# Kernel optimization log

Measured on AMD Instinct MI355X. Metric: run time of the kernel, lower is better.

The kernel has to match this reference:

```python
"""Hybrid chunk-causal streaming-encoder trunk: DEPTH layers, each with parallel head groups.

Inputs: x (BATCH, SEQ, D_MODEL) float32, mem (BATCH, N_MEM, D_MODEL) float32, and per-layer
parameters stacked on a leading DEPTH axis. Output: (BATCH, SEQ, D_MODEL).
Per layer:
  x += 0.5 * SwiGLU_a(RMSNorm(x))                                  (macaron half-step, before mixing)
  h  = RMSNorm(x); one combined projection h @ W_in split into column groups for
       [retention | RG-LRU | GLA | HGRN2]; outputs concatenated -> W_out; x += that
  x += CrossAttn(RMSNorm(x), RMSNorm(mem))                          (4 heads, 256 memory tokens)
  x += 0.5 * SwiGLU_b(RMSNorm(x))                                  (macaron half-step, after mixing)
Final RMSNorm.
Chunk-causality (CHUNK frames): retention and GLA read their whole chunk plus all earlier frames;
RG-LRU and HGRN2 are strictly forward-in-time recurrences.
"""
import jax, jax.numpy as jnp
from jax import lax
import numpy as np

D_MODEL = 1024
BATCH = 16
SEQ = 4096
DEPTH = 4

CHUNK = 64
N_MEM = 256
N_GROUPS = 4
GROUP = D_MODEL // N_GROUPS
RET_HEADS = 4
RET_HD = GROUP // RET_HEADS
ROPE_BASE = 10000.0
LRU_WIDTH = GROUP
LRU_BLOCKS = 4
LRU_BD = LRU_WIDTH // LRU_BLOCKS
CONV_W = 4
LRU_C = 8.0
GLA_HEADS = 4
GLA_DK = GROUP // 2
GLA_DV = GROUP
GLA_RANK = 16
GLA_TAU = 16.0
HGRN_HEADS = 4
XA_HEADS = 4
XA_HD = D_MODEL // XA_HEADS
D_FF = 2816
EPS = 1e-6
IN_SPLITS = (GROUP, GROUP, GROUP, GROUP,
             LRU_WIDTH, LRU_WIDTH,
             GLA_DK, GLA_DK, GLA_DV, GLA_RANK, GLA_DV,
             GROUP, GROUP, GROUP, GROUP)
D_IN = 8 * GROUP + 2 * LRU_WIDTH + 2 * GLA_DK + 2 * GLA_DV + GLA_RANK


def rms_norm(x, g):
    xf = x.astype(jnp.float32)
    y = xf * lax.rsqrt(jnp.mean(xf * xf, axis=-1, keepdims=True) + EPS)
    return (y * g.astype(jnp.float32)).astype(x.dtype)


def head_norm(o):
    of = o.astype(jnp.float32)
    mu = jnp.mean(of, axis=-1, keepdims=True)
    var = jnp.mean(jnp.square(of - mu), axis=-1, keepdims=True)
    return ((of - mu) * lax.rsqrt(var + EPS)).astype(o.dtype)


def swiglu(x, w_gu, w_down):
    g, u = jnp.split(x @ w_gu, 2, axis=-1)
    return (jax.nn.silu(g) * u) @ w_down


def to_heads(t, n_heads):
    b, s, _ = t.shape
    return t.reshape(b, s, n_heads, -1).transpose(0, 2, 1, 3)


def from_heads(t):
    b, h, s, d = t.shape
    return t.transpose(0, 2, 1, 3).reshape(b, s, h * d)


def rope(t, cos, sin):
    t1, t2 = jnp.split(t, 2, axis=-1)
    return jnp.concatenate([t1 * cos - t2 * sin, t1 * sin + t2 * cos], axis=-1)


def chunk_gated_linear_attn(q, k, v, log_f, causal_in_chunk):
    """Chunkwise form of S_t = diag(f_t) S_{t-1} + k_t^T v_t, o_t = q_t S_t.
    q, k: (B,H,S,dk); v: (B,H,S,dv); log_f: (B,H,S,dk) <= 0.
    Inside a chunk, frames j,m interact with decay prod of f between them, exp(-|b_j - b_m|)
    (b = within-chunk cumulative log decay); if causal_in_chunk, only m <= j.
    Earlier chunks are read through the carried state. Returns (B,H,S,dv)."""
    b_, h_, s_, dk = q.shape
    dv = v.shape[-1]
    nc = s_ // CHUNK

    def to_chunks(t):
        return jnp.moveaxis(t.reshape(b_, h_, nc, CHUNK, t.shape[-1]), 2, 0)

    pos = jnp.arange(CHUNK)
    if causal_in_chunk:
        mask = pos[:, None] >= pos[None, :]
    else:
        mask = jnp.ones((CHUNK, CHUNK), dtype=bool)

    def step(state, inp):
        qc, kc, vc, gc = (t.astype(jnp.float32) for t in inp)
        cum = jnp.cumsum(gc, axis=2)
        decay = jnp.exp(-jnp.abs(cum[:, :, :, None, :] - cum[:, :, None, :, :]))
        decay = jnp.where(mask[None, None, :, :, None], decay, 0.0)
        scores = jnp.einsum("bhjd,bhmd,bhjmd->bhjm", qc, kc, decay)
        out = (jnp.einsum("bhjm,bhme->bhje", scores, vc)
               + jnp.einsum("bhjd,bhde->bhje", qc * jnp.exp(cum), state))
        last = cum[:, :, -1, :]
        state = (jnp.exp(last)[..., None] * state
                 + jnp.einsum("bhmd,bhme->bhde", kc * jnp.exp(last[:, :, None, :] - cum), vc))
        return state, out

    state0 = jnp.zeros((b_, h_, dk, dv), jnp.float32)
    _, out = lax.scan(step, state0, (to_chunks(q), to_chunks(k), to_chunks(v), to_chunks(log_f)))
    return jnp.moveaxis(out, 0, 2).reshape(b_, h_, s_, dv).astype(v.dtype)


def retention_group(q, k, v, g, cos, sin):
    qh = rope(to_heads(q, RET_HEADS), cos, sin)
    kh = rope(to_heads(k, RET_HEADS), cos, sin) * (RET_HD ** -0.5)
    vh = to_heads(v, RET_HEADS)
    log_gamma = jnp.log1p(-jnp.exp2(-5.0 - jnp.arange(RET_HEADS, dtype=jnp.float32)))
    log_f = jnp.broadcast_to(log_gamma[None, :, None, None], qh.shape)
    o = chunk_gated_linear_attn(qh, kh, vh, log_f, causal_in_chunk=False)
    return jax.nn.silu(g) * from_heads(head_norm(o))


def rglru_group(xb, gate, conv_w, conv_b, wa, ba, wx, bx, lam):
    b_, s_, w_ = xb.shape
    xc = lax.conv_general_dilated(xb, conv_w[:, None, :], window_strides=(1,),
                                  padding=[(CONV_W - 1, 0)],
                                  dimension_numbers=("NWC", "WIO", "NWC"),
                                  feature_group_count=w_) + conv_b
    xblk = xc.reshape(b_, s_, LRU_BLOCKS, LRU_BD)
    r = jax.nn.sigmoid(jnp.einsum("bsnd,nde->bsne", xblk, wa).reshape(b_, s_, w_) + ba)
    i = jax.nn.sigmoid(jnp.einsum("bsnd,nde->bsne", xblk, wx).reshape(b_, s_, w_) + bx)
    log_a = (LRU_C * r.astype(jnp.float32)) * jax.nn.log_sigmoid(lam.astype(jnp.float32))
    a = jnp.exp(log_a)
    u = jnp.sqrt(-jnp.expm1(2.0 * log_a)) * (i * xc).astype(jnp.float32)

    def combine(left, right):
        a1, b1 = left
        a2, b2 = right
        return a1 * a2, a2 * b1 + b2

    _, h = lax.associative_scan(combine, (a, u), axis=1)
    return h.astype(xb.dtype) * jax.nn.gelu(gate)


def gla_group(q, k, v, a_lr, g, w_a2, b_a):
    qh = to_heads(q, GLA_HEADS) * ((GLA_DK // GLA_HEADS) ** -0.5)
    kh = to_heads(k, GLA_HEADS)
    vh = to_heads(v, GLA_HEADS)
    a_pre = (a_lr @ w_a2 + b_a).astype(jnp.float32)
    log_f = to_heads(jax.nn.log_sigmoid(a_pre) / GLA_TAU, GLA_HEADS)
    o = chunk_gated_linear_attn(qh, kh, vh, log_f, causal_in_chunk=False)
    return jax.nn.silu(g) * from_heads(head_norm(o))


def hgrn2_group(q, f_pre, i, g, lb):
    fp = f_pre.astype(jnp.float32)
    lbf = lb.astype(jnp.float32)
    log_f = jnp.logaddexp(jnp.log(lbf), jnp.log1p(-lbf) + jax.nn.log_sigmoid(fp))
    k = ((1.0 - lbf) * jax.nn.sigmoid(-fp)).astype(q.dtype)
    qh = to_heads(jax.nn.silu(q), HGRN_HEADS)
    o = chunk_gated_linear_attn(qh, to_heads(k, HGRN_HEADS), to_heads(i, HGRN_HEADS),
                                to_heads(log_f, HGRN_HEADS), causal_in_chunk=True)
    return jax.nn.silu(g) * from_heads(head_norm(o))


def cross_attention(h, m, wq, wkv, wo):
    qh = to_heads(h @ wq, XA_HEADS)
    k, v = jnp.split(m @ wkv, 2, axis=-1)
    kh = to_heads(k, XA_HEADS)
    vh = to_heads(v, XA_HEADS)
    s = jnp.einsum("bhqd,bhkd->bhqk", qh, kh).astype(jnp.float32) * (XA_HD ** -0.5)
    p = jax.nn.softmax(s, axis=-1).astype(vh.dtype)
    return from_heads(jnp.einsum("bhqk,bhkd->bhqd", p, vh)) @ wo


def setup_inputs(seed: int = 0) -> dict:
    key = jax.random.key(seed)
    ks = iter(jax.random.split(key, 64))
    L = DEPTH

    def nrm(shape, fan_in):
        return jax.random.normal(next(ks), shape, jnp.float32) * (fan_in ** -0.5)

    def gain(shape):
        return 1.0 + 0.02 * jax.random.normal(next(ks), shape, jnp.float32)

    def small(shape):
        return 0.01 * jax.random.normal(next(ks), shape, jnp.float32)

    x = jax.random.normal(next(ks), (BATCH, SEQ, D_MODEL), jnp.float32)
    mem = jax.random.normal(next(ks), (BATCH, N_MEM, D_MODEL), jnp.float32)
    u = jax.random.uniform(next(ks), (L, LRU_WIDTH), jnp.float32, minval=0.9, maxval=0.999)
    s = u ** (1.0 / LRU_C)
    lru_lambda = jnp.log(s) - jnp.log1p(-s)
    return {
        "x": x,
        "mem": mem,
        "ffn1_norm": gain((L, D_MODEL)),
        "ffn1_w_gu": nrm((L, D_MODEL, 2 * D_FF), D_MODEL),
        "ffn1_w_down": nrm((L, D_FF, D_MODEL), D_FF),
        "mix_norm": gain((L, D_MODEL)),
        "w_in": nrm((L, D_MODEL, D_IN), D_MODEL),
        "w_out": nrm((L, N_GROUPS * GROUP, D_MODEL), N_GROUPS * GROUP),
        "lru_conv_w": nrm((L, CONV_W, LRU_WIDTH), CONV_W),
        "lru_conv_b": small((L, LRU_WIDTH)),
        "lru_wa": nrm((L, LRU_BLOCKS, LRU_BD, LRU_BD), LRU_BD),
        "lru_ba": small((L, LRU_WIDTH)),
        "lru_wx": nrm((L, LRU_BLOCKS, LRU_BD, LRU_BD), LRU_BD),
        "lru_bx": small((L, LRU_WIDTH)),
        "lru_lambda": lru_lambda,
        "gla_w_a2": nrm((L, GLA_RANK, GLA_DK), GLA_RANK),
        "gla_b_a": small((L, GLA_DK)),
        "hgrn_lb_logits": 0.1 * jax.random.normal(next(ks), (L, GROUP), jnp.float32),
        "xattn_norm": gain((L, D_MODEL)),
        "mem_norm": gain((L, D_MODEL)),
        "xattn_wq": nrm((L, D_MODEL, D_MODEL), D_MODEL),
        "xattn_wkv": nrm((L, D_MODEL, 2 * D_MODEL), D_MODEL),
        "xattn_wo": nrm((L, D_MODEL, D_MODEL), D_MODEL),
        "ffn2_norm": gain((L, D_MODEL)),
        "ffn2_w_gu": nrm((L, D_MODEL, 2 * D_FF), D_MODEL),
        "ffn2_w_down": nrm((L, D_FF, D_MODEL), D_FF),
        "final_norm": gain((D_MODEL,)),
    }


def reference(x, mem, ffn1_norm, ffn1_w_gu, ffn1_w_down, mix_norm, w_in, w_out,
              lru_conv_w, lru_conv_b, lru_wa, lru_ba, lru_wx, lru_bx, lru_lambda,
              gla_w_a2, gla_b_a, hgrn_lb_logits, xattn_norm, mem_norm,
              xattn_wq, xattn_wkv, xattn_wo, ffn2_norm, ffn2_w_gu, ffn2_w_down, final_norm):
    seq = x.shape[1]
    inv_freq = ROPE_BASE ** (-jnp.arange(RET_HD // 2, dtype=jnp.float32) / (RET_HD // 2))
    ang = jnp.arange(seq, dtype=jnp.float32)[:, None] * inv_freq[None, :]
    cos = jnp.cos(ang).astype(x.dtype)
    sin = jnp.sin(ang).astype(x.dtype)
    lb_cum = jnp.cumsum(jax.nn.softmax(hgrn_lb_logits.astype(jnp.float32), axis=0), axis=0)
    lb_all = lb_cum - lb_cum[0:1]
    split_at = [int(c) for c in np.cumsum(IN_SPLITS)[:-1]]

    for l in range(DEPTH):
        x = x + 0.5 * swiglu(rms_norm(x, ffn1_norm[l]), ffn1_w_gu[l], ffn1_w_down[l])
        h = rms_norm(x, mix_norm[l])
        (rq, rk, rv, rg, lx, lg, gq, gk, gv, ga, gg, hq, hf, hi, hg) = jnp.split(h @ w_in[l], split_at, axis=-1)
        y = jnp.concatenate([
            retention_group(rq, rk, rv, rg, cos, sin),
            rglru_group(lx, lg, lru_conv_w[l], lru_conv_b[l], lru_wa[l], lru_ba[l],
                        lru_wx[l], lru_bx[l], lru_lambda[l]),
            gla_group(gq, gk, gv, ga, gg, gla_w_a2[l], gla_b_a[l]),
            hgrn2_group(hq, hf, hi, hg, lb_all[l]),
        ], axis=-1)
        x = x + y @ w_out[l]
        x = x + cross_attention(rms_norm(x, xattn_norm[l]), rms_norm(mem, mem_norm[l]),
                                xattn_wq[l], xattn_wkv[l], xattn_wo[l])
        x = x + 0.5 * swiglu(rms_norm(x, ffn2_norm[l]), ffn2_w_gu[l], ffn2_w_down[l])
    return rms_norm(x, final_norm)
```

## Files before the change

### kernel.hip

```cpp
#include <hip/hip_runtime.h>
#include <hip/hip_cooperative_groups.h>
#include <cstdio>
#include <cstdint>
#include <cmath>
namespace cg = cooperative_groups;

#ifndef REP_MIX
#define REP_MIX 1
#endif
#ifndef REP_PREP
#define REP_PREP 1
#endif
#ifndef REP_SYNC
#define REP_SYNC 1
#endif
#ifndef REP_GSWI
#define REP_GSWI 1
#endif
#ifndef REP_NORM
#define REP_NORM 1
#endif
#ifndef MK_ONE_LAUNCH
#define MK_ONE_LAUNCH 1
#endif

#define LAS __attribute__((address_space(3)))
typedef unsigned short bf16_t;
typedef short bf16x8 __attribute__((ext_vector_type(8)));
typedef float f32x4 __attribute__((ext_vector_type(4)));
typedef unsigned u32x4 __attribute__((ext_vector_type(4)));
typedef unsigned u32x2 __attribute__((ext_vector_type(2)));

constexpr int TT = 65536, DM = 1024, FF = 2816, DIN = 3344, DINP = 3584, NL = 4, SEQ = 4096;
constexpr float EPS = 1e-6f;
constexpr size_t MiB = 1u << 20;
constexpr size_t WS_ROPE = 1 * MiB;
constexpr size_t WS_W = 2 * MiB, LAYER_W = 50 * MiB;
constexpr size_t W_GU1 = 0, W_D1 = 11 * MiB, W_IN = W_D1 + 5632 * 1024, W_OUT = W_IN + 7 * MiB, W_Q = W_OUT + 2 * MiB, W_KV = W_Q + 2 * MiB,
                 W_O = W_KV + 4 * MiB, W_GU2 = W_O + 2 * MiB, W_D2 = W_GU2 + 11 * MiB;
static_assert(W_D2 + 5632 * 1024 == LAYER_W, "weight map");
constexpr size_t WS_MEMN = 202 * MiB;
constexpr size_t WS_KV = 234 * MiB;
constexpr size_t WS_HN = 298 * MiB;
constexpr size_t WS_PROJ = 426 * MiB;
constexpr size_t WS_XM = WS_PROJ + 128 * MiB;
constexpr size_t WS_XN = WS_PROJ + 160 * MiB;
constexpr size_t WS_END = 874 * MiB;

struct Params {
    const float* in[27];
    float* out; unsigned char* ws;
    float inv_freq[32];
    int lo, hi;
};


constexpr int LDS_BYTES = 147456;
constexpr int PARAM_OFF = LDS_BYTES - 1024;
struct Ctx {
    LAS unsigned char* lds;
    __device__ __forceinline__ unsigned long long q(int i) const { const LAS unsigned* pw = (const LAS unsigned*)(lds + PARAM_OFF) + 2 * i;
        const unsigned lo = __builtin_amdgcn_readfirstlane(pw[0]), hi = __builtin_amdgcn_readfirstlane(pw[1]); return ((unsigned long long)hi << 32) | lo; }
    __device__ __forceinline__ const float* in(int i) const { return (const float*)q(i); }
    __device__ __forceinline__ float* out() const { return (float*)q(27); }
    __device__ __forceinline__ unsigned char* ws() const { return (unsigned char*)q(28); }
    __device__ __forceinline__ float invf(int d) const { return ((const LAS float*)(lds + PARAM_OFF))[58 + d]; }
    __device__ __forceinline__ int lo() const { return __builtin_amdgcn_readfirstlane(((const LAS int*)(lds + PARAM_OFF))[90]); }
    __device__ __forceinline__ int hi() const { return __builtin_amdgcn_readfirstlane(((const LAS int*)(lds + PARAM_OFF))[91]); }
};
static_assert(sizeof(Params) == 368, "Params layout");

__device__ __forceinline__ int opaque_tid() { int t = threadIdx.x; asm volatile("" : "+v"(t)); return t; }
__device__ __forceinline__ unsigned f2bf(float f) { unsigned u = __float_as_uint(f); return (u + 0x7fffu + ((u >> 16) & 1u)) >> 16; }
__device__ __forceinline__ unsigned pk2(float lo, float hi) { return f2bf(lo) | (f2bf(hi) << 16); }
__device__ __forceinline__ float bflo(unsigned w) { return __uint_as_float(w << 16); }
__device__ __forceinline__ float bfhi(unsigned w) { return __uint_as_float(w & 0xffff0000u); }
__device__ __forceinline__ float sigmoidf_(float x) { return 1.0f / (1.0f + __expf(-x)); }
__device__ __forceinline__ float siluf_(float x) { return x / (1.0f + __expf(-x)); }
__device__ __forceinline__ float wave_sum(float v) {
#pragma unroll
    for (int o = 1; o < 64; o <<= 1) v += __shfl_xor(v, o);
    return v;
}

namespace pg8 {
constexpr int BM = 256, BK = 64, HALF = 128, HTB = HALF * BK * 2, STAGE_BYTES = 8 * HTB, NXCD = 8, WGM = 8;
__host__ __device__ __forceinline__ int lds_byte(int r, int c) { const int st = (r >> 4) * 2 + (c >> 5), rr = r & 15, cc = c & 31, ob = rr * 64 + cc * 2; return st * 1024 + (ob ^ (((ob >> 9) & 1) << 5)); }
__host__ __device__ __forceinline__ void stage_rc(int b, int& R, int& C) { const int st = b / 1024, sb = b % 1024, swz = sb ^ (((sb >> 9) & 1) << 5); R = (st >> 1) * 16 + swz / 64; C = (st & 1) * 32 + (swz % 64) / 2; }
__host__ __device__ __forceinline__ int perm32(int rho) { const int n = rho >> 4, i = rho & 15; return 8 * (i >> 2) + 4 * n + (i & 3); }

struct Unit { size_t offA, offB, offC; };
struct Gemm { const char* A; const char* Bt; int lda, ldb, K; };

struct Sched {
    int kind, nM, nN, nwg, G, c, ldc, cw;
    size_t tA, tB, bB;
    __device__ __forceinline__ bool next(int i, Unit& u) const {
        const long L = (long)i * G + c; if (L >= nwg) return false;
        if (kind <= 1) {
            int wgid = (int)L; { const int q = nwg / NXCD, r = nwg % NXCD, xcd = wgid % NXCD, off = wgid / NXCD; wgid = (xcd < r ? xcd * (q + 1) : r * (q + 1) + (xcd - r) * q) + off; }
            const int nig = WGM * nN, gid = wgid / nig, fm = gid * WGM, gsz = (nM - fm) < WGM ? (nM - fm) : WGM;
            const int pm = fm + ((wgid % nig) % gsz), pn = (wgid % nig) / gsz;
            u.offA = (size_t)pm * tA; u.offB = (size_t)pn * tB + (kind == 1 ? (size_t)(pm >> 4) * bB : (size_t)0); u.offC = (size_t)pm * 256 * ldc + (size_t)pn * cw;
        } else if (kind == 2) {
            const int ll = (int)L >> 7, r = (int)L & 127, pm = r >> 3, pn = r & 7;
            u.offA = (size_t)ll * (4096 * 1024 * 2) + (size_t)pm * tA; u.offB = (size_t)ll * LAYER_W + (size_t)pn * tB; u.offC = (size_t)ll * (4096 * 2048) + (size_t)pm * 256 * 2048 + (size_t)pn * 256;
        } else if (kind == 3) {
            const int z = (int)L >> 2, pn = (int)L & 3, b = z >> 2, h = z & 3;
            u.offA = ((size_t)(b * 256) * 2048 + h * 256) * 2; u.offB = ((size_t)pn * 256 * 1024 + h * 256) * 2; u.offC = (size_t)b * 1024 * 1024 + (size_t)(h * 256) * 1024 + pn * 256;
        } else {
            const int z = (int)L >> 2, pm = (int)L & 3, b = z >> 2, h = z & 3;
            u.offA = ((size_t)pm * 256 * 1024 + h * 256) * 2; u.offB = ((size_t)(b * 256) * 2048 + 1024 + h * 256) * 2; u.offC = (size_t)b * 1024 * 1024 + (size_t)(pm * 256) * 1024 + h * 256;
        }
        return true;
    }
};

__device__ __forceinline__ unsigned cvt_pk_bf16(float lo, float hi) { unsigned r; asm volatile("v_cvt_pk_bf16_f32 %0, %1, %2" : "=v"(r) : "v"(lo), "v"(hi)); return r; }

struct EpiBf16 {
    static constexpr bool PERM = true;
    bf16_t* O; int ldc; float sc;
    __device__ __forceinline__ void operator()(const f32x4 (&acc)[2][2][4][2], const Unit& u, int wr, int wc, int fr, int fq) const {
        bf16_t* base = O + u.offC + (size_t)(wr * 64 + fr) * ldc + wc * 32 + 8 * fq;
#pragma unroll
        for (int ai = 0; ai < 2; ++ai)
#pragma unroll
            for (int m = 0; m < 4; ++m) { bf16_t* rowp = base + (size_t)(ai * HALF + m * 16) * ldc;
#pragma unroll
                for (int bj = 0; bj < 2; ++bj) { const f32x4 v0 = acc[ai][bj][m][0] * sc, v1 = acc[ai][bj][m][1] * sc;
                    u32x4 w; w.x = cvt_pk_bf16(v0[0], v0[1]); w.y = cvt_pk_bf16(v0[2], v0[3]); w.z = cvt_pk_bf16(v1[0], v1[1]); w.w = cvt_pk_bf16(v1[2], v1[3]);
                    *(u32x4*)(rowp + bj * HALF) = w; } }
    }
};
struct EpiSwi {
    static constexpr bool PERM = true;
    bf16_t* O; int ldc;
    __device__ __forceinline__ void operator()(const f32x4 (&acc)[2][2][4][2], const Unit& u, int wr, int wc, int fr, int fq) const {
        bf16_t* base = O + u.offC + (size_t)(wr * 64 + fr) * ldc + wc * 32 + 8 * fq;
#pragma unroll
        for (int ai = 0; ai < 2; ++ai)
#pragma unroll
            for (int m = 0; m < 4; ++m) { bf16_t* rowp = base + (size_t)(ai * HALF + m * 16) * ldc;
                float r[8];
#pragma unroll
                for (int n = 0; n < 2; ++n)
#pragma unroll
                    for (int e = 0; e < 4; ++e) { const float g = acc[ai][0][m][n][e], up = acc[ai][1][m][n][e]; r[n * 4 + e] = g * __builtin_amdgcn_rcpf(1.0f + __expf(-g)) * up; }
                u32x4 w; w.x = cvt_pk_bf16(r[0], r[1]); w.y = cvt_pk_bf16(r[2], r[3]); w.z = cvt_pk_bf16(r[4], r[5]); w.w = cvt_pk_bf16(r[6], r[7]);
                *(u32x4*)rowp = w; }
    }
};
struct EpiRes {
    static constexpr bool PERM = false;
    float* X; float sc;
    __device__ __forceinline__ void operator()(const f32x4 (&acc)[2][2][4][2], const Unit& u, int wr, int wc, int fr, int fq) const {
        float* base = X + u.offC + (size_t)(wr * 64 + fr) * 1024 + wc * 32 + 4 * fq;
#pragma unroll
        for (int ai = 0; ai < 2; ++ai)
#pragma unroll
            for (int m = 0; m < 4; ++m) { float* rowp = base + (size_t)(ai * HALF + m * 16) * 1024;
#pragma unroll
                for (int bj = 0; bj < 2; ++bj)
#pragma unroll
                    for (int n = 0; n < 2; ++n) { f32x4* q = (f32x4*)(rowp + bj * HALF + n * 16); *q = *q + acc[ai][bj][m][n] * sc; } }
    }
};

template <class Epi>
__device__ __forceinline__ void gemm_phase(LAS unsigned char* lds, const Gemm g, const Sched& S, const Epi& E) {
    const int tid = opaque_tid(), wid = __builtin_amdgcn_readfirstlane(tid >> 6), lane = tid & 63, wr = wid >> 2, wc = wid & 3, fr = lane & 15, fq = lane >> 4;
    const int K = g.K, nt = K / BK;
    unsigned voffA[2], voffB[2];
#pragma unroll
    for (int i = 0; i < 2; ++i) { int R, C; stage_rc(tid * 16 + i * 8192, R, C); const int Rb = Epi::PERM ? ((R & ~31) + perm32(R & 31)) : R;
        voffA[i] = (unsigned)(R * g.lda + C) * 2u; voffB[i] = (unsigned)(Rb * g.ldb + C) * 2u; }
    const size_t kstep = (size_t)(BK * 2);
    const size_t hstepA = (size_t)HALF * g.lda * 2, hstepB = (size_t)HALF * g.ldb * 2;
    const unsigned ldsw = (unsigned)wid * 1024u;
    const int aoff = lds_byte(wr * 64 + fr, fq * 8), boff = lds_byte(wc * 32 + fr, fq * 8);
#define PG8_SA(b, h) (((b) * 2 + (h)) * HTB)
#define PG8_SB(b, h) ((4 + (b) * 2 + (h)) * HTB)
#define PG8_STAGE(bufoff, gbase, voff) do { _Pragma("unroll") for (int _i = 0; _i < 2; ++_i) \
        __builtin_amdgcn_global_load_lds((const unsigned*)((const char*)(gbase) + (voff)[_i]), (LAS unsigned*)(lds + (bufoff) + ldsw + _i * 8192), 16, 0, 0); } while (0)
#define PG8_LDA(dst, b, h) do { _Pragma("unroll") for (int m = 0; m < 4; ++m) _Pragma("unroll") for (int k = 0; k < 2; ++k) dst[m][k] = *(const LAS bf16x8*)(lds + PG8_SA(b, h) + aoff + m * 2048 + k * 1024); } while (0)
#define PG8_LDB(dst, b, h) do { _Pragma("unroll") for (int n = 0; n < 2; ++n) _Pragma("unroll") for (int k = 0; k < 2; ++k) dst[n][k] = *(const LAS bf16x8*)(lds + PG8_SB(b, h) + boff + n * 2048 + k * 1024); } while (0)
#define PG8_MMA(ai, bj, At, Bt) do { __builtin_amdgcn_s_setprio(1); _Pragma("unroll") for (int m = 0; m < 4; ++m) _Pragma("unroll") for (int n = 0; n < 2; ++n) _Pragma("unroll") for (int k = 0; k < 2; ++k) \
        acc[ai][bj][m][n] = __builtin_amdgcn_mfma_f32_16x16x32_bf16(Bt[n][k], At[m][k], acc[ai][bj][m][n], 0, 0, 0); __builtin_amdgcn_s_setprio(0); } while (0)
#define PG8_WAIT_V(n) asm volatile("s_waitcnt vmcnt(" #n ")" ::: "memory")
#define PG8_WAIT_L(n) asm volatile("s_waitcnt lgkmcnt(" #n ")" ::: "memory")
#define PG8_BAR __builtin_amdgcn_s_barrier()
#define PG8_SCHED __builtin_amdgcn_sched_barrier(0)
    Unit cur, nxt; int ui = 0;
    if (!S.next(0, cur)) return;
    f32x4 acc[2][2][4][2];
#pragma unroll
    for (int a = 0; a < 2; ++a)
#pragma unroll
        for (int b = 0; b < 2; ++b)
#pragma unroll
            for (int m = 0; m < 4; ++m)
#pragma unroll
                for (int n = 0; n < 2; ++n) acc[a][b][m][n] = (f32x4){0.f, 0.f, 0.f, 0.f};
    bf16x8 At[4][2], B0[2][2], B1[2][2];
    const char* cA = g.A + cur.offA; const char* cB = g.Bt + cur.offB;
    PG8_STAGE(PG8_SB(0, 0), cB, voffB); PG8_STAGE(PG8_SB(0, 1), cB + hstepB, voffB); PG8_STAGE(PG8_SA(0, 0), cA, voffA); PG8_STAGE(PG8_SA(0, 1), cA + hstepA, voffA);
    if (wr == 1) PG8_BAR;
    PG8_WAIT_V(2); PG8_BAR;
    PG8_STAGE(PG8_SB(1, 0), cB + kstep, voffB); PG8_STAGE(PG8_SA(1, 0), cA + kstep, voffA); PG8_STAGE(PG8_SB(1, 1), cB + hstepB + kstep, voffB);
    PG8_WAIT_V(6); PG8_BAR;
    for (;;) {
        const bool has_next = S.next(ui + 1, nxt);
        const char* nA = has_next ? g.A + nxt.offA : cA; const char* nB = has_next ? g.Bt + nxt.offB : cB;
        for (int t = 0; t < nt; t += 2) {
            const bool last = (t == nt - 2);
            const char* a1 = cA + (size_t)(t + 1) * kstep;
            const char* a2 = last ? nA : cA + (size_t)(t + 2) * kstep; const char* b2 = last ? nB : cB + (size_t)(t + 2) * kstep;
            const char* a3 = a2 + kstep; const char* b3 = b2 + kstep;
            PG8_LDB(B0, 0, 0); PG8_LDB(B1, 0, 1); PG8_SCHED; PG8_LDA(At, 0, 0); PG8_STAGE(PG8_SA(1, 1), a1 + hstepA, voffA);
            PG8_WAIT_V(8); PG8_WAIT_L(0); PG8_BAR; PG8_MMA(0, 0, At, B0); PG8_MMA(0, 1, At, B1); PG8_BAR; PG8_SCHED;
            PG8_LDA(At, 0, 1); PG8_STAGE(PG8_SB(0, 0), b2, voffB); PG8_STAGE(PG8_SB(0, 1), b2 + hstepB, voffB); PG8_STAGE(PG8_SA(0, 0), a2, voffA);
            PG8_WAIT_V(8); PG8_WAIT_L(0); PG8_BAR; PG8_MMA(1, 0, At, B0); PG8_MMA(1, 1, At, B1); PG8_BAR; PG8_SCHED;
            PG8_LDB(B0, 1, 0); PG8_LDB(B1, 1, 1); PG8_SCHED; PG8_LDA(At, 1, 0); PG8_STAGE(PG8_SA(0, 1), a2 + hstepA, voffA);
            PG8_WAIT_V(8); PG8_WAIT_L(0); PG8_BAR; PG8_MMA(0, 0, At, B0); PG8_MMA(0, 1, At, B1); PG8_BAR; PG8_SCHED;
            PG8_LDA(At, 1, 1); PG8_STAGE(PG8_SB(1, 0), b3, voffB); PG8_STAGE(PG8_SB(1, 1), b3 + hstepB, voffB); PG8_STAGE(PG8_SA(1, 0), a3, voffA);
            PG8_WAIT_V(8); PG8_WAIT_L(0); PG8_BAR; PG8_MMA(1, 0, At, B0); PG8_MMA(1, 1, At, B1); PG8_BAR; PG8_SCHED;
        }
        if (wr == 0) PG8_BAR;
        E(acc, cur, wr, wc, fr, fq);
        if (!has_next) break;
#pragma unroll
        for (int a = 0; a < 2; ++a)
#pragma unroll
            for (int b = 0; b < 2; ++b)
#pragma unroll
                for (int m = 0; m < 4; ++m)
#pragma unroll
                    for (int n = 0; n < 2; ++n) acc[a][b][m][n] = (f32x4){0.f, 0.f, 0.f, 0.f};
        cur = nxt; cA = nA; cB = nB; ++ui;
        if (wr == 1) PG8_BAR;
    }
    PG8_WAIT_V(0);
    PG8_BAR;
#undef PG8_SA
#undef PG8_SB
#undef PG8_STAGE
#undef PG8_LDA
#undef PG8_LDB
#undef PG8_MMA
#undef PG8_WAIT_V
#undef PG8_WAIT_L
#undef PG8_BAR
#undef PG8_SCHED
}
}

__device__ __forceinline__ void transpose_item(const float* W, int K, int N, bf16_t* WT, int out_row0, int k0, int n0, LAS float* scr, int lane) {
    const int n = n0 + (lane & 31);
#pragma unroll 8
    for (int i = 0; i < 32; ++i) { const int kk = 2 * i + (lane >> 5); scr[kk * 33 + (lane & 31)] = (n < N) ? W[(size_t)(k0 + kk) * N + n] : 0.f; }
    asm volatile("s_waitcnt lgkmcnt(0)" ::: "memory");
    const int c = lane & 7;
#pragma unroll
    for (int j = 0; j < 4; ++j) { const int nn = (lane >> 3) + 8 * j; const LAS float* s = scr + (8 * c) * 33 + nn;
        u32x4 o; o.x = pk2(s[0 * 33], s[1 * 33]); o.y = pk2(s[2 * 33], s[3 * 33]); o.z = pk2(s[4 * 33], s[5 * 33]); o.w = pk2(s[6 * 33], s[7 * 33]);
        *(u32x4*)(WT + (size_t)(out_row0 + nn) * K + k0 + 8 * c) = o; }
    asm volatile("s_waitcnt lgkmcnt(0)" ::: "memory");
}

__device__ __forceinline__ void rms_row(const float* xrow, const float* gain, bf16_t* orow, float* copyrow, int lane) {
    const f32x4* xr = (const f32x4*)xrow + lane; const f32x4* gr = (const f32x4*)gain + lane;
    f32x4 v[4]; float s = 0.f;
#pragma unroll
    for (int j = 0; j < 4; ++j) { v[j] = xr[64 * j]; s += (v[j].x * v[j].x + v[j].y * v[j].y) + (v[j].z * v[j].z + v[j].w * v[j].w); }
    if (copyrow) {
#pragma unroll
        for (int j = 0; j < 4; ++j) ((f32x4*)copyrow + lane)[64 * j] = v[j];
    }
    const float rstd = rsqrtf(wave_sum(s) * (1.f / 1024.f) + EPS);
    unsigned long long* o8 = (unsigned long long*)orow + lane;
#pragma unroll
    for (int j = 0; j < 4; ++j) { const f32x4 gg = gr[64 * j]; const f32x4 y = v[j] * rstd * gg;
        o8[64 * j] = (unsigned long long)pk2(y.x, y.y) | ((unsigned long long)pk2(y.z, y.w) << 32); }
}

__device__ __forceinline__ void phase_prep(const Ctx p, LAS unsigned char* lds) {
    const int tid = opaque_tid(), lane = tid & 63, wave = tid >> 6;
    const int gw = blockIdx.x * 8 + wave, NGW = gridDim.x * 8;
    LAS float* scr = (LAS float*)(lds + wave * 16384);
    constexpr int I_GU = 16 * 176, I_D = 44 * 32, I_IN = 16 * 112, I_OUT = 16 * 32, I_KV = 16 * 64, I_O = 16 * 32;
    constexpr int PER_LAYER = 2 * I_GU + 2 * I_D + I_IN + I_OUT + I_KV + I_O;
    for (int it = gw; it < NL * PER_LAYER; it += NGW) {
        const int l = it / PER_LAYER; int r = it % PER_LAYER;
        unsigned char* wl = p.ws() + WS_W + (size_t)l * LAYER_W;
        const float* W; int K, N, NP; bf16_t* WT; int gu = 0;
        if (r < I_GU) { W = p.in(3) + (size_t)l * 1024 * 5632; K = 1024; N = 5632; NP = 5632; WT = (bf16_t*)(wl + W_GU1); gu = 1; }
        else if ((r -= I_GU) < I_GU) { W = p.in(24) + (size_t)l * 1024 * 5632; K = 1024; N = 5632; NP = 5632; WT = (bf16_t*)(wl + W_GU2); gu = 1; }
        else if ((r -= I_GU) < I_D) { W = p.in(4) + (size_t)l * 2816 * 1024; K = 2816; N = 1024; NP = 1024; WT = (bf16_t*)(wl + W_D1); }
        else if ((r -= I_D) < I_D) { W = p.in(25) + (size_t)l * 2816 * 1024; K = 2816; N = 1024; NP = 1024; WT = (bf16_t*)(wl + W_D2); }
        else if ((r -= I_D) < I_IN) { W = p.in(6) + (size_t)l * 1024 * DIN; K = 1024; N = DIN; NP = DINP; WT = (bf16_t*)(wl + W_IN); }
        else if ((r -= I_IN) < I_OUT) { W = p.in(7) + (size_t)l * 1024 * 1024; K = 1024; N = 1024; NP = 1024; WT = (bf16_t*)(wl + W_OUT); }
        else if ((r -= I_OUT) < I_KV) { W = p.in(21) + (size_t)l * 1024 * 2048; K = 1024; N = 2048; NP = 2048; WT = (bf16_t*)(wl + W_KV); }
        else { r -= I_KV; W = p.in(22) + (size_t)l * 1024 * 1024; K = 1024; N = 1024; NP = 1024; WT = (bf16_t*)(wl + W_O); }
        const int nblk = NP / 32, kb = r / nblk, nb = r % nblk, n0 = nb * 32;
        int orow = n0;
        if (gu) { const int f = (n0 < 2816) ? n0 : n0 - 2816; orow = (f >> 7) * 256 + (f & 127) + ((n0 < 2816) ? 0 : 128); }
        transpose_item(W, K, N, WT, orow, kb * 64, n0, scr, lane);
    }
    const int gt = blockIdx.x * 512 + tid, NGT = gridDim.x * 512;
    for (int i = gt; i < NL * 1024 * 1024 / 4; i += NGT) {
        const int l = i / (1024 * 1024 / 4), e = i % (1024 * 1024 / 4);
        const f32x4 v = ((const f32x4*)(p.in(20) + (size_t)l * 1024 * 1024))[e];
        u32x2 o; o.x = pk2(v.x, v.y); o.y = pk2(v.z, v.w);
        ((u32x2*)(p.ws() + WS_W + (size_t)l * LAYER_W + W_Q))[e] = o;
    }
    float* rc = (float*)(p.ws() + WS_ROPE); float* rs = rc + 4096 * 32;
    for (int i = gt; i < 4096 * 32; i += NGT) {
        const int s = i >> 5, d = i & 31;
        const float ang = (float)s * p.invf(d);
        const float n = rintf(ang * 0.15915494309189535f);
        float r = fmaf(-n, 6.2831854820251465f, ang); r = fmaf(-n, -1.7484555e-07f, r);
        rc[i] = cosf(r); rs[i] = sinf(r);
    }
    for (int m = gw; m < NL * 4096; m += NGW) { const int l = m >> 12, rr = m & 4095;
        rms_row(p.in(1) + (size_t)rr * 1024, p.in(19) + l * 1024, (bf16_t*)(p.ws() + WS_MEMN) + (size_t)m * 1024, nullptr, lane); }
}

__device__ __forceinline__ void phase_norm(const Ctx p, const float* src, const float* gain, float* copy) {
    const int tid_ = opaque_tid(), lane = tid_ & 63, wave = tid_ >> 6;
    const int gw = blockIdx.x * 8 + wave, NGW = gridDim.x * 8;
    bf16_t* hn = (bf16_t*)(p.ws() + WS_HN);
    for (int m = gw; m < TT; m += NGW) rms_row(src + (size_t)m * 1024, gain, hn + (size_t)m * 1024, copy ? copy + (size_t)m * 1024 : nullptr, lane);
}

__device__ __forceinline__ void phase_final(const Ctx p) {
    const int tid_ = opaque_tid(), lane = tid_ & 63, wave = tid_ >> 6;
    const int gw = blockIdx.x * 8 + wave, NGW = gridDim.x * 8;
    const f32x4* gr = (const f32x4*)p.in(26) + lane;
    for (int m = gw; m < TT; m += NGW) {
        f32x4* xr = (f32x4*)(p.out() + (size_t)m * 1024) + lane;
        f32x4 v[4]; float s = 0.f;
#pragma unroll
        for (int j = 0; j < 4; ++j) { v[j] = xr[64 * j]; s += (v[j].x * v[j].x + v[j].y * v[j].y) + (v[j].z * v[j].z + v[j].w * v[j].w); }
        const float rstd = rsqrtf(wave_sum(s) * (1.f / 1024.f) + EPS);
#pragma unroll
        for (int j = 0; j < 4; ++j) xr[64 * j] = v[j] * rstd * gr[64 * j];
    }
}

__device__ __forceinline__ void phase_softmax(const Ctx p) {
    const int tid_ = opaque_tid(), lane = tid_ & 63, wave = tid_ >> 6;
    const int gw = blockIdx.x * 8 + wave, NGW = gridDim.x * 8;
    bf16_t* S = (bf16_t*)(p.ws() + WS_PROJ);
    for (int m = gw; m < TT; m += NGW) {
        u32x4* rp = (u32x4*)(S + (size_t)m * 1024) + lane * 2;
        const u32x4 w0 = rp[0], w1 = rp[1];
        float v[16];
        v[0] = bflo(w0.x); v[1] = bfhi(w0.x); v[2] = bflo(w0.y); v[3] = bfhi(w0.y); v[4] = bflo(w0.z); v[5] = bfhi(w0.z); v[6] = bflo(w0.w); v[7] = bfhi(w0.w);
        v[8] = bflo(w1.x); v[9] = bfhi(w1.x); v[10] = bflo(w1.y); v[11] = bfhi(w1.y); v[12] = bflo(w1.z); v[13] = bfhi(w1.z); v[14] = bflo(w1.w); v[15] = bfhi(w1.w);
        float mx = v[0];
#pragma unroll
        for (int i = 1; i < 16; ++i) mx = fmaxf(mx, v[i]);
#pragma unroll
        for (int o = 1; o < 16; o <<= 1) mx = fmaxf(mx, __shfl_xor(mx, o));
        float sum = 0.f;
#pragma unroll
        for (int i = 0; i < 16; ++i) { v[i] = __expf(v[i] - mx); sum += v[i]; }
#pragma unroll
        for (int o = 1; o < 16; o <<= 1) sum += __shfl_xor(sum, o);
        const float inv = 1.0f / sum;
        u32x4 o0, o1;
        o0.x = pk2(v[0] * inv, v[1] * inv); o0.y = pk2(v[2] * inv, v[3] * inv); o0.z = pk2(v[4] * inv, v[5] * inv); o0.w = pk2(v[6] * inv, v[7] * inv);
        o1.x = pk2(v[8] * inv, v[9] * inv); o1.y = pk2(v[10] * inv, v[11] * inv); o1.z = pk2(v[12] * inv, v[13] * inv); o1.w = pk2(v[14] * inv, v[15] * inv);
        rp[0] = o0; rp[1] = o1;
    }
}

constexpr int PQ = 68;
constexpr int PB = 72;
constexpr int ARRB = 64 * PB * 2;
constexpr int M_QP = 0, M_QN = M_QP + ARRB, M_KN = M_QN + ARRB, M_KP = M_KN + ARRB, M_KNT = M_KP + ARRB, M_VT = M_KNT + ARRB, M_SC = M_VT + ARRB, M_STT = M_SC + ARRB,
              M_G = M_STT + ARRB, M_SEG = M_G + 64 * PQ * 4, M_CL = M_SEG + 8 * 64 * 4, M_RF = M_CL + 256, M_W2 = M_RF + 256, M_BA = M_W2 + 2048, M_END = M_BA + 128;
static_assert(M_END <= PARAM_OFF, "mixer LDS");
#define LBAR() do { asm volatile("s_waitcnt lgkmcnt(0)" ::: "memory"); __builtin_amdgcn_s_barrier(); asm volatile("" ::: "memory"); } while (0)

__device__ __forceinline__ void unpack8(const u32x4 w, float (&f)[8]) {
    f[0] = bflo(w.x); f[1] = bfhi(w.x); f[2] = bflo(w.y); f[3] = bfhi(w.y); f[4] = bflo(w.z); f[5] = bfhi(w.z); f[6] = bflo(w.w); f[7] = bfhi(w.w);
}
__device__ __forceinline__ bf16x8 ldfrag(LAS unsigned char* arr, int r0, int k0, int lane) {
    return *(const LAS bf16x8*)(arr + (((r0 + (lane & 15)) * PB + k0 + ((lane >> 4) << 3)) << 1));
}
__device__ __forceinline__ void st4bf(LAS unsigned char* arr, int r, int c, float a, float b, float c2, float d) {
    u32x2 w; w.x = pk2(a, b); w.y = pk2(c2, d); *(LAS u32x2*)(arr + ((r * PB + c) << 1)) = w;
}
__device__ __forceinline__ void st1bf(LAS unsigned char* arr, int r, int c, float a) { *(LAS unsigned short*)(arr + ((r * PB + c) << 1)) = (unsigned short)f2bf(a); }
#define MFMA16(a, b, c) __builtin_amdgcn_mfma_f32_16x16x32_bf16((a), (b), (c), 0, 0, 0)

template <int MIX>
__device__ __forceinline__ void mix_load(const bf16_t* pr, const float* rope, int h, int cgp, u32x4& r0, u32x4& r1, u32x4& r2, u32x4& r3, u32x4& rv) {
    if constexpr (MIX == 0) {
        rv = *(const u32x4*)(pr + 512 + h * 64 + cgp * 8);
        const u32x2 a = *(const u32x2*)(pr + h * 64 + 4 * cgp), b = *(const u32x2*)(pr + h * 64 + 32 + 4 * cgp);
        const u32x2 c = *(const u32x2*)(pr + 256 + h * 64 + 4 * cgp), d = *(const u32x2*)(pr + 256 + h * 64 + 32 + 4 * cgp);
        r0 = (u32x4){a.x, a.y, b.x, b.y}; r1 = (u32x4){c.x, c.y, d.x, d.y};
        r2 = *(const u32x4*)(rope + 4 * cgp); r3 = *(const u32x4*)(rope + 4096 * 32 + 4 * cgp);
    } else if constexpr (MIX == 2) {
        rv = *(const u32x4*)(pr + 1792 + h * 64 + cgp * 8);
        const u32x2 a = *(const u32x2*)(pr + 1536 + h * 32 + 4 * cgp), b = *(const u32x2*)(pr + 1664 + h * 32 + 4 * cgp);
        r0 = (u32x4){a.x, a.y, b.x, b.y}; r1 = *(const u32x4*)(pr + 2048); r2 = *(const u32x4*)(pr + 2056); r3 = r2;
    } else {
        rv = *(const u32x4*)(pr + 2832 + h * 64 + cgp * 8);
        r0 = *(const u32x4*)(pr + 2320 + h * 64 + 8 * cgp); r1 = *(const u32x4*)(pr + 2576 + h * 64 + 8 * cgp); r2 = r1; r3 = r1;
    }
}

template <int MIX>
__device__ __forceinline__ void gla_chain(const Ctx p, int l, int b, int h, LAS unsigned char* lds) {
    constexpr int DK = (MIX == 2) ? 32 : 64;
    constexpr bool CAUSAL = (MIX == 3);
    constexpr int NE = DK / 8, NG = NE / 4, KS = DK / 32;
    constexpr int GOFF = MIX == 0 ? 768 : (MIX == 2 ? 2064 : 3088);
    constexpr int YOFF = MIX == 0 ? 0 : (MIX == 2 ? 512 : 768);
    const int tid = opaque_tid(), lane = tid & 63, w = __builtin_amdgcn_readfirstlane(tid >> 6), row = tid >> 3, cgp = tid & 7, quad = lane >> 4, l15 = lane & 15;
    LAS unsigned char* QP = lds + M_QP; LAS unsigned char* QN = lds + M_QN; LAS unsigned char* KN = lds + M_KN; LAS unsigned char* KP = lds + M_KP;
    LAS unsigned char* KNT = lds + M_KNT; LAS unsigned char* VT = lds + M_VT; LAS unsigned char* SC = lds + M_SC; LAS unsigned char* STT = lds + M_STT;
    LAS float* G = (LAS float*)(lds + M_G); LAS float* SEG = (LAS float*)(lds + M_SEG); LAS float* CL = (LAS float*)(lds + M_CL); LAS float* RF = (LAS float*)(lds + M_RF);
    LAS float* W2 = (LAS float*)(lds + M_W2); LAS float* BA = (LAS float*)(lds + M_BA);
    const bf16_t* proj = (const bf16_t*)(p.ws() + WS_PROJ) + (size_t)b * SEQ * DINP;
    bf16_t* Y = (bf16_t*)(p.ws() + WS_HN) + (size_t)b * SEQ * 1024;
    const float* rope = (const float*)(p.ws() + WS_ROPE);
    const int gb0 = (MIX == 3) ? 8 * cgp : 4 * cgp, gb1 = (MIX == 0) ? 32 + 4 * cgp : 8 * cgp + 4;
    f32x4 S[4];
#pragma unroll
    for (int i = 0; i < 4; ++i) S[i] = (f32x4){0.f, 0.f, 0.f, 0.f};
    float lbv[8];
#pragma unroll
    for (int i = 0; i < 8; ++i) lbv[i] = 0.f;
    float lg = 0.f;
    if constexpr (MIX == 0) lg = log1pf(-exp2f(-5.0f - (float)h));
    LBAR();
    if constexpr (MIX == 2) {
        const float* w2 = p.in(15) + (size_t)l * 16 * 128; const float* ba = p.in(16) + (size_t)l * 128;
        { const int r = tid >> 5, d = tid & 31; W2[r * 32 + d] = w2[r * 128 + h * 32 + d]; }
        if (tid < 32) BA[tid] = ba[h * 32 + tid];
    }
    if constexpr (MIX == 3) {
        const float* lg4 = p.in(17);
#pragma unroll
        for (int i = 0; i < 8; ++i) { const int ch = h * 64 + cgp * 8 + i;
            const float a0 = lg4[ch], a1 = lg4[256 + ch], a2 = lg4[512 + ch], a3 = lg4[768 + ch];
            const float mx = fmaxf(fmaxf(a0, a1), fmaxf(a2, a3));
            const float e0 = expf(a0 - mx), e1 = expf(a1 - mx), e2 = expf(a2 - mx), e3 = expf(a3 - mx);
            const float inv = 1.0f / (e0 + e1 + e2 + e3);
            float lb = 0.f; if (l >= 1) lb += e1 * inv; if (l >= 2) lb += e2 * inv; if (l >= 3) lb += e3 * inv;
            lbv[i] = lb; }
    }
    u32x4 r0, r1, r2, r3, rv;
    mix_load<MIX>(proj + (size_t)row * DINP, rope + (size_t)row * 32, h, cgp, r0, r1, r2, r3, rv);
    for (int c = 0; c < 64; ++c) {
        LBAR();
        const int t0 = c * 64;
        u32x2 gt[4];
        if (w < 4) {
#pragma unroll
            for (int et = 0; et < 4; ++et) gt[et] = *(const u32x2*)(proj + (size_t)(t0 + 16 * w + l15) * DINP + GOFF + h * 64 + 16 * et + 4 * quad);
        }
        float q[NE], k[NE], g[NE];
        { float vv[8]; unpack8(rv, vv);
#pragma unroll
          for (int i = 0; i < 8; ++i) st1bf(VT, cgp * 8 + i, row, vv[i]); }
        if constexpr (MIX == 0) {
            const float q1[4] = {bflo(r0.x), bfhi(r0.x), bflo(r0.y), bfhi(r0.y)}, q2[4] = {bflo(r0.z), bfhi(r0.z), bflo(r0.w), bfhi(r0.w)};
            const float k1[4] = {bflo(r1.x), bfhi(r1.x), bflo(r1.y), bfhi(r1.y)}, k2[4] = {bflo(r1.z), bfhi(r1.z), bflo(r1.w), bfhi(r1.w)};
            const float cs[4] = {__uint_as_float(r2.x), __uint_as_float(r2.y), __uint_as_float(r2.z), __uint_as_float(r2.w)};
            const float sn[4] = {__uint_as_float(r3.x), __uint_as_float(r3.y), __uint_as_float(r3.z), __uint_as_float(r3.w)};
#pragma unroll
            for (int i = 0; i < 4; ++i) { q[i] = q1[i] * cs[i] - q2[i] * sn[i]; q[4 + i] = q1[i] * sn[i] + q2[i] * cs[i];
                k[i] = (k1[i] * cs[i] - k2[i] * sn[i]) * 0.125f; k[4 + i] = (k1[i] * sn[i] + k2[i] * cs[i]) * 0.125f; g[i] = lg; g[4 + i] = lg; }
        } else if constexpr (MIX == 2) {
            const float qq[4] = {bflo(r0.x), bfhi(r0.x), bflo(r0.y), bfhi(r0.y)}, kk[4] = {bflo(r0.z), bfhi(r0.z), bflo(r0.w), bfhi(r0.w)};
            float al[16];
            { float t8[8]; unpack8(r1, t8);
#pragma unroll
              for (int i = 0; i < 8; ++i) al[i] = t8[i];
              unpack8(r2, t8);
#pragma unroll
              for (int i = 0; i < 8; ++i) al[8 + i] = t8[i]; }
#pragma unroll
            for (int i = 0; i < 4; ++i) {
                float a = BA[gb0 + i];
#pragma unroll
                for (int r = 0; r < 16; ++r) a += al[r] * W2[r * 32 + gb0 + i];
                const float ls = -(fmaxf(-a, 0.f) + logf(1.0f + __expf(-fabsf(a))));
                q[i] = qq[i] * 0.17677669529663687f; k[i] = kk[i]; g[i] = ls * 0.0625f; }
        } else {
            float qq[8], ff[8]; unpack8(r0, qq); unpack8(r1, ff);
#pragma unroll
            for (int i = 0; i < 8; ++i) {
                const float sg = 1.0f / (1.0f + __expf(-ff[i])), nsg = 1.0f / (1.0f + __expf(ff[i]));
                q[i] = siluf_(qq[i]); k[i] = (1.0f - lbv[i]) * nsg; g[i] = logf(lbv[i] + (1.0f - lbv[i]) * sg); }
        }
#pragma unroll
        for (int gq = 0; gq < NG; ++gq) { const int db = gq ? gb1 : gb0; *(LAS f32x4*)(G + row * PQ + db) = (f32x4){g[4 * gq], g[4 * gq + 1], g[4 * gq + 2], g[4 * gq + 3]}; }
        if (c < 63) mix_load<MIX>(proj + (size_t)(t0 + 64 + row) * DINP, rope + (size_t)(t0 + 64 + row) * 32, h, cgp, r0, r1, r2, r3, rv);
        LBAR();
        const int seg = tid / DK, sd = tid % DK;
        if (tid < 8 * DK) { float cum = 0.f;
#pragma unroll
            for (int r = 0; r < 8; ++r) { cum += G[(8 * seg + r) * PQ + sd]; G[(8 * seg + r) * PQ + sd] = cum; }
            SEG[seg * 64 + sd] = cum; }
        LBAR();
        if (tid < 8 * DK) { float off = 0.f;
#pragma unroll
            for (int s = 0; s < 7; ++s) off += (s < seg) ? SEG[s * 64 + sd] : 0.f;
            float last = 0.f;
#pragma unroll
            for (int r = 0; r < 8; ++r) { last = G[(8 * seg + r) * PQ + sd] + off; G[(8 * seg + r) * PQ + sd] = last; }
            if (seg == 3) RF[sd] = last;
            if (seg == 7) CL[sd] = last; }
        LBAR();
#pragma unroll
        for (int gq = 0; gq < NG; ++gq) { const int db = gq ? gb1 : gb0;
            const f32x4 cv = *(const LAS f32x4*)(G + row * PQ + db), rf = *(const LAS f32x4*)(RF + db);
            float e1[4], e2[4];
#pragma unroll
            for (int i = 0; i < 4; ++i) { e1[i] = __expf(cv[i] - rf[i]); e2[i] = __expf(rf[i] - cv[i]); }
            st4bf(QP, row, db, q[4 * gq] * e1[0], q[4 * gq + 1] * e1[1], q[4 * gq + 2] * e1[2], q[4 * gq + 3] * e1[3]);
            st4bf(KN, row, db, k[4 * gq] * e2[0], k[4 * gq + 1] * e2[1], k[4 * gq + 2] * e2[2], k[4 * gq + 3] * e2[3]);
#pragma unroll
            for (int i = 0; i < 4; ++i) st1bf(KNT, db + i, row, k[4 * gq + i] * e2[i]);
            if constexpr (!CAUSAL) {
                st4bf(QN, row, db, q[4 * gq] * e2[0], q[4 * gq + 1] * e2[1], q[4 * gq + 2] * e2[2], q[4 * gq + 3] * e2[3]);
                st4bf(KP, row, db, k[4 * gq] * e1[0], k[4 * gq + 1] * e1[1], k[4 * gq + 2] * e1[2], k[4 * gq + 3] * e1[3]); } }
        if (w >= 4 && (w - 4) < DK / 16) { const int dd = 16 * (w - 4) + 4 * quad; const f32x4 rf = *(const LAS f32x4*)(RF + dd);
            const float x0 = __expf(rf[0]), x1 = __expf(rf[1]), x2 = __expf(rf[2]), x3 = __expf(rf[3]);
#pragma unroll
            for (int et = 0; et < 4; ++et) st4bf(STT, 16 * et + l15, dd, x0 * S[et][0], x1 * S[et][1], x2 * S[et][2], x3 * S[et][3]); }
        LBAR();
        {
            const int j0 = 16 * (w >> 1);
            bf16x8 bqp[KS], bqn[KS];
#pragma unroll
            for (int ks = 0; ks < KS; ++ks) { bqp[ks] = ldfrag(QP, j0, 32 * ks, lane); if constexpr (!CAUSAL) bqn[ks] = ldfrag(QN, j0, 32 * ks, lane); else bqn[ks] = bqp[ks]; }
#pragma unroll
            for (int tc = 0; tc < 2; ++tc) { const int m0 = 16 * (2 * (w & 1) + tc);
                f32x4 lo = (f32x4){0.f, 0.f, 0.f, 0.f}, up = lo;
#pragma unroll
                for (int ks = 0; ks < KS; ++ks) { lo = MFMA16(ldfrag(KN, m0, 32 * ks, lane), bqp[ks], lo);
                    if constexpr (!CAUSAL) up = MFMA16(ldfrag(KP, m0, 32 * ks, lane), bqn[ks], up); }
                const int j = j0 + l15, m = m0 + 4 * quad;
                float v[4];
#pragma unroll
                for (int i = 0; i < 4; ++i) v[i] = (m + i <= j) ? lo[i] : (CAUSAL ? 0.f : up[i]);
                st4bf(SC, j, m, v[0], v[1], v[2], v[3]); }
        }
        LBAR();
        if (w < 4) {
            const int j0 = 16 * w;
            bf16x8 bsc[2], bq[KS];
            bsc[0] = ldfrag(SC, j0, 0, lane); bsc[1] = ldfrag(SC, j0, 32, lane);
#pragma unroll
            for (int ks = 0; ks < KS; ++ks) bq[ks] = ldfrag(QP, j0, 32 * ks, lane);
            f32x4 o[4];
#pragma unroll
            for (int et = 0; et < 4; ++et) { f32x4 a = (f32x4){0.f, 0.f, 0.f, 0.f};
                a = MFMA16(ldfrag(VT, 16 * et, 0, lane), bsc[0], a); a = MFMA16(ldfrag(VT, 16 * et, 32, lane), bsc[1], a);
#pragma unroll
                for (int ks = 0; ks < KS; ++ks) a = MFMA16(ldfrag(STT, 16 * et, 32 * ks, lane), bq[ks], a);
                o[et] = a; }
            float s = 0.f;
#pragma unroll
            for (int et = 0; et < 4; ++et) s += (o[et][0] + o[et][1]) + (o[et][2] + o[et][3]);
            s += __shfl_xor(s, 16); s += __shfl_xor(s, 32);
            const float mu = s * (1.0f / 64.0f);
            float qv = 0.f;
#pragma unroll
            for (int et = 0; et < 4; ++et) { o[et] = o[et] - mu; qv += (o[et][0] * o[et][0] + o[et][1] * o[et][1]) + (o[et][2] * o[et][2] + o[et][3] * o[et][3]); }
            qv += __shfl_xor(qv, 16); qv += __shfl_xor(qv, 32);
            const float rstd = rsqrtf(qv * (1.0f / 64.0f) + EPS);
            bf16_t* yr = Y + (size_t)(t0 + j0 + l15) * 1024 + YOFF + h * 64 + 4 * quad;
#pragma unroll
            for (int et = 0; et < 4; ++et) { const float g0 = bflo(gt[et].x), g1 = bfhi(gt[et].x), g2 = bflo(gt[et].y), g3 = bfhi(gt[et].y);
                u32x2 wv; wv.x = pk2(siluf_(g0) * o[et][0] * rstd, siluf_(g1) * o[et][1] * rstd); wv.y = pk2(siluf_(g2) * o[et][2] * rstd, siluf_(g3) * o[et][3] * rstd);
                *(u32x2*)(yr + 16 * et) = wv; }
        } else if ((w - 4) < DK / 16) {
            const int d0 = 16 * (w - 4);
            const bf16x8 a0 = ldfrag(KNT, d0, 0, lane), a1 = ldfrag(KNT, d0, 32, lane);
            const f32x4 cl = *(const LAS f32x4*)(CL + d0 + 4 * quad), rf = *(const LAS f32x4*)(RF + d0 + 4 * quad);
            f32x4 ec, ef;
#pragma unroll
            for (int i = 0; i < 4; ++i) { ec[i] = __expf(cl[i]); ef[i] = __expf(cl[i] - rf[i]); }
#pragma unroll
            for (int et = 0; et < 4; ++et) { f32x4 a = (f32x4){0.f, 0.f, 0.f, 0.f};
                a = MFMA16(a0, ldfrag(VT, 16 * et, 0, lane), a); a = MFMA16(a1, ldfrag(VT, 16 * et, 32, lane), a);
                S[et] = ec * S[et] + ef * a; }
        }
    }
    LBAR();
}

constexpr int R_XB = 0, R_XCF = 17408, R_XCB = R_XCF + 64 * PQ * 4, R_WAT = R_XCB + ARRB, R_WXT = R_WAT + ARRB, R_AA = R_WXT + ARRB, R_UU = R_AA + 16384, R_CW = R_UU + 16384,
              R_CB = R_CW + 1024, R_BA = R_CB + 256, R_BX = R_BA + 256, R_LS = R_BX + 256, R_END = R_LS + 256;
static_assert(R_END <= PARAM_OFF, "lru LDS");

__device__ __forceinline__ void lru_chain(const Ctx p, int l, int b, int n, LAS unsigned char* lds) {
    const int tid = opaque_tid(), lane = tid & 63, w = __builtin_amdgcn_readfirstlane(tid >> 6), row = tid >> 3, cgp = tid & 7, quad = lane >> 4, l15 = lane & 15;
    LAS float* XB = (LAS float*)(lds + R_XB); LAS float* XCF = (LAS float*)(lds + R_XCF); LAS unsigned char* XCB = lds + R_XCB; LAS unsigned char* WAT = lds + R_WAT; LAS unsigned char* WXT = lds + R_WXT;
    LAS float* AA = (LAS float*)(lds + R_AA); LAS float* UU = (LAS float*)(lds + R_UU); LAS float* CW = (LAS float*)(lds + R_CW); LAS float* CB = (LAS float*)(lds + R_CB);
    LAS float* BAv = (LAS float*)(lds + R_BA); LAS float* BXv = (LAS float*)(lds + R_BX); LAS float* LS = (LAS float*)(lds + R_LS);
    const bf16_t* proj = (const bf16_t*)(p.ws() + WS_PROJ) + (size_t)b * SEQ * DINP;
    bf16_t* Y = (bf16_t*)(p.ws() + WS_HN) + (size_t)b * SEQ * 1024;
    LBAR();
    { const float* wa = p.in(10) + ((size_t)l * 4 + n) * 4096; const float* wx = p.in(12) + ((size_t)l * 4 + n) * 4096;
#pragma unroll
      for (int i = 0; i < 8; ++i) { const int idx = tid + 512 * i, d = idx >> 6, e = idx & 63; st1bf(WAT, e, d, wa[idx]); st1bf(WXT, e, d, wx[idx]); }
      if (tid < 256) CW[tid] = p.in(8)[(size_t)l * 1024 + (tid >> 6) * 256 + n * 64 + (tid & 63)];
      if (tid < 64) { const int ch = n * 64 + tid; CB[tid] = p.in(9)[(size_t)l * 256 + ch]; BAv[tid] = p.in(11)[(size_t)l * 256 + ch]; BXv[tid] = p.in(13)[(size_t)l * 256 + ch];
          const float lam = p.in(14)[(size_t)l * 256 + ch]; LS[tid] = -8.0f * (fmaxf(-lam, 0.f) + log1pf(expf(-fabsf(lam)))); }
      if (tid < 192) XB[tid] = 0.f; }
    float hreg = 0.f;
    u32x4 xr = *(const u32x4*)(proj + (size_t)row * DINP + 1024 + n * 64 + cgp * 8);
    for (int c = 0; c < 64; ++c) {
        LBAR();
        const int t0 = c * 64;
        const u32x4 gr = *(const u32x4*)(proj + (size_t)(t0 + row) * DINP + 1280 + n * 64 + cgp * 8);
        float xv[8]; unpack8(xr, xv);
#pragma unroll
        for (int i = 0; i < 8; ++i) XB[(row + 3) * 64 + cgp * 8 + i] = xv[i];
        if (c < 63) xr = *(const u32x4*)(proj + (size_t)(t0 + 64 + row) * DINP + 1024 + n * 64 + cgp * 8);
        LBAR();
        { float xc[8];
#pragma unroll
          for (int i = 0; i < 8; ++i) { const int ch = cgp * 8 + i;
              xc[i] = CB[ch] + CW[ch] * XB[row * 64 + ch] + CW[64 + ch] * XB[(row + 1) * 64 + ch] + CW[128 + ch] * XB[(row + 2) * 64 + ch] + CW[192 + ch] * XB[(row + 3) * 64 + ch]; }
          *(LAS f32x4*)(XCF + row * PQ + cgp * 8) = (f32x4){xc[0], xc[1], xc[2], xc[3]}; *(LAS f32x4*)(XCF + row * PQ + cgp * 8 + 4) = (f32x4){xc[4], xc[5], xc[6], xc[7]};
          u32x4 wv; wv.x = pk2(xc[0], xc[1]); wv.y = pk2(xc[2], xc[3]); wv.z = pk2(xc[4], xc[5]); wv.w = pk2(xc[6], xc[7]);
          *(LAS u32x4*)(XCB + ((row * PB + cgp * 8) << 1)) = wv; }
        LBAR();
        if (row >= 61) {
#pragma unroll
            for (int i = 0; i < 8; ++i) XB[(row - 61) * 64 + cgp * 8 + i] = xv[i]; }
        {
            const int tt = 16 * (w >> 1);
            const bf16x8 b0 = ldfrag(XCB, tt, 0, lane), b1 = ldfrag(XCB, tt, 32, lane);
#pragma unroll
            for (int tc = 0; tc < 2; ++tc) { const int e0 = 16 * (2 * (w & 1) + tc);
                f32x4 ar = (f32x4){0.f, 0.f, 0.f, 0.f}, ai = ar;
                ar = MFMA16(ldfrag(WAT, e0, 0, lane), b0, ar); ar = MFMA16(ldfrag(WAT, e0, 32, lane), b1, ar);
                ai = MFMA16(ldfrag(WXT, e0, 0, lane), b0, ai); ai = MFMA16(ldfrag(WXT, e0, 32, lane), b1, ai);
                const int t = tt + l15, e4 = e0 + 4 * quad;
                const f32x4 ba = *(const LAS f32x4*)(BAv + e4), bx = *(const LAS f32x4*)(BXv + e4), ls = *(const LAS f32x4*)(LS + e4), xc = *(const LAS f32x4*)(XCF + t * PQ + e4);
                f32x4 av, uv;
#pragma unroll
                for (int i = 0; i < 4; ++i) { const float r = sigmoidf_(ar[i] + ba[i]), ig = sigmoidf_(ai[i] + bx[i]);
                    const float la = r * ls[i]; av[i] = __expf(la); uv[i] = sqrtf(-expm1f(2.0f * la)) * (ig * xc[i]); }
                *(LAS f32x4*)(AA + t * 64 + e4) = av; *(LAS f32x4*)(UU + t * 64 + e4) = uv; }
        }
        LBAR();
        if (tid < 64) {
#pragma unroll 16
            for (int t = 0; t < 64; ++t) { hreg = AA[t * 64 + tid] * hreg + UU[t * 64 + tid]; UU[t * 64 + tid] = hreg; } }
        LBAR();
        { float gv[8]; unpack8(gr, gv);
          float o[8];
#pragma unroll
          for (int i = 0; i < 8; ++i) { const float x = gv[i], z = 0.7978845608028654f * (x + 0.044715f * x * x * x);
              const float th = 1.0f - 2.0f / (1.0f + __expf(2.0f * z)); o[i] = UU[row * 64 + cgp * 8 + i] * 0.5f * x * (1.0f + th); }
          u32x4 wv; wv.x = pk2(o[0], o[1]); wv.y = pk2(o[2], o[3]); wv.z = pk2(o[4], o[5]); wv.w = pk2(o[6], o[7]);
          *(u32x4*)(Y + (size_t)(t0 + row) * 1024 + 256 + n * 64 + cgp * 8) = wv; }
    }
    LBAR();
}

__device__ __forceinline__ void phase_mix(const Ctx p, int l, LAS unsigned char* lds) {
    LAS unsigned char* sm = lds;
    for (int cid = blockIdx.x; cid < 256; cid += gridDim.x) {
        const int mixer = cid & 3, w = cid >> 2, b = w >> 2, h = w & 3;
        if (mixer == 0) gla_chain<0>(p, l, b, h, sm);
        else if (mixer == 1) lru_chain(p, l, b, h, sm);
        else if (mixer == 2) gla_chain<2>(p, l, b, h, sm);
        else gla_chain<3>(p, l, b, h, sm);
    }
}


#define XB_TMO      128
#define XB_XCNT(j)  (256  + 64 * (j))
#define XB_XSUB(j)  (1280 + 64 * (j))
#define XB_XGEN(j)  (2304 + 64 * (j))
#define XB_TOP      3328
#define XB_TOPGEN   3392
#define XCD_BAR_WORDS 3456
#define XB_SPIN_CAP (1u << 22)
__device__ __forceinline__ unsigned xb_ld(unsigned* p)              { return __hip_atomic_load(p, __ATOMIC_RELAXED, __HIP_MEMORY_SCOPE_AGENT); }
__device__ __forceinline__ unsigned xb_add(unsigned* p, unsigned v) { return __hip_atomic_fetch_add(p, v, __ATOMIC_RELAXED, __HIP_MEMORY_SCOPE_AGENT); }
__device__ __forceinline__ unsigned xb_xcc_id() { return (unsigned)__builtin_amdgcn_s_getreg((3 << 11) | 20) & 0xFu; }
#define XB_SPIN(cond, bar) do { unsigned _sp = 0; while (cond) { __builtin_amdgcn_s_sleep(1); \
    if ((++_sp & 255u) == 0u) { if (xb_ld(&(bar)[XB_TMO])) break; if (_sp > XB_SPIN_CAP) { atomicAdd(&(bar)[XB_TMO], 1u); break; } } } } while (0)
struct XcdBarrier { unsigned* bar; unsigned x; volatile LAS unsigned* st; };
__device__ __forceinline__ XcdBarrier xcd_barrier_post(unsigned* bar, volatile LAS unsigned* st) {
    XcdBarrier b; b.bar = bar; b.x = xb_xcc_id(); b.st = st;
    if (threadIdx.x == 0) (void)xb_add(&bar[XB_XCNT(b.x)], 1u);
    return b;
}
__device__ __forceinline__ void xcd_barrier_complete(unsigned* bar, unsigned x, unsigned& nloc, unsigned& nx) {
    const unsigned G = gridDim.x * gridDim.y * gridDim.z;
    unsigned sum, cnt, mine, sp = 0u;
    for (;;) {
        sum = 0u; cnt = 0u; mine = 0u;
#pragma unroll
        for (unsigned j = 0; j < 16; ++j) { const unsigned c = xb_ld(&bar[XB_XCNT(j)]); sum += c; cnt += (c > 0u) ? 1u : 0u; mine = (j == x) ? c : mine; }
        if (sum == G) break;
        __builtin_amdgcn_s_sleep(1);
        if ((++sp & 255u) == 0u) { if (xb_ld(&bar[XB_TMO])) break; if (sp > XB_SPIN_CAP) { atomicAdd(&bar[XB_TMO], 1u); break; } }
    }
    nloc = mine > 0u ? mine : 1u; nx = cnt > 0u ? cnt : 1u;
}
__device__ __forceinline__ void xcd_barrier(const XcdBarrier& b) {
    asm volatile("s_waitcnt vmcnt(0)" ::: "memory");
    __syncthreads();
    if (threadIdx.x == 0) {
        unsigned* bar = b.bar;
        __builtin_amdgcn_s_waitcnt(0);
        unsigned nloc = b.st[0], nx = b.st[1];
        if (nloc == 0u) { xcd_barrier_complete(bar, b.x, nloc, nx); b.st[0] = nloc; b.st[1] = nx; }
        const unsigned old = xb_add(&bar[XB_XSUB(b.x)], 1u);
        const unsigned gen = old / nloc;
        if (old + 1u == (gen + 1u) * nloc) {
            __builtin_amdgcn_fence(__ATOMIC_RELEASE, "agent");
            asm volatile("s_waitcnt vmcnt(0)" ::: "memory");
            const unsigned og = xb_add(&bar[XB_TOP], 1u);
            const unsigned tg = og / nx;
            if (og + 1u == (tg + 1u) * nx) xb_add(&bar[XB_TOPGEN], 1u);
            else XB_SPIN(xb_ld(&bar[XB_TOPGEN]) == tg, bar);
            __builtin_amdgcn_fence(__ATOMIC_ACQUIRE, "agent");
            xb_add(&bar[XB_XGEN(b.x)], 1u);
            asm volatile("s_waitcnt vmcnt(0)" ::: "memory");
        } else {
            XB_SPIN(xb_ld(&bar[XB_XGEN(b.x)]) == gen, bar);
            __builtin_amdgcn_fence(__ATOMIC_ACQUIRE, "agent");
            asm volatile("s_waitcnt vmcnt(0)" ::: "memory");
        }
    }
    __syncthreads();
}

enum { T_PREP = 0, T_NORM, T_GBF, T_GSWI, T_GRES, T_MIX, T_SOFTMAX, T_FINAL };
constexpr int NSTEPS = 2 + 16 * NL + 1;
__host__ __device__ __forceinline__ void decode_step(int st, int& type, int& l, int& sub, bool& sync) {
    sync = true; l = 0; sub = 0;
    if (st == 0) { type = T_PREP; return; }
    if (st == 1) { type = T_GBF; sub = 0; return; }
    if (st == NSTEPS - 1) { type = T_FINAL; return; }
    const int r = (st - 2) & 15; l = (st - 2) >> 4;
    switch (r) {
        case 0: type = T_NORM; sub = 0; break;
        case 1: type = T_GSWI; sub = 0; break;
        case 2: type = T_GRES; sub = 0; break;
        case 3: type = T_NORM; sub = 1; break;
        case 4: type = T_GBF; sub = 1; break;
        case 5: type = T_MIX; break;
        case 6: type = T_GRES; sub = 1; break;
        case 7: type = T_NORM; sub = 2; sync = false; break;
        case 8: type = T_GBF; sub = 2; sync = false; break;
        case 9: type = T_GBF; sub = 3; break;
        case 10: type = T_GBF; sub = 4; break;
        case 11: type = T_SOFTMAX; break;
        case 12: type = T_GRES; sub = 2; break;
        case 13: type = T_NORM; sub = 3; break;
        case 14: type = T_GSWI; sub = 1; break;
        default: type = T_GRES; sub = 3; break;
    }
}

__global__ void __launch_bounds__(512, 2) fwd_kernel(Params pk) {
    extern __shared__ __attribute__((aligned(16))) unsigned char lds_raw[];
    LAS unsigned char* lds = (LAS unsigned char*)lds_raw;
    { const unsigned* ka = (const unsigned*)__builtin_amdgcn_kernarg_segment_ptr();
      if (threadIdx.x < sizeof(Params) / 4) ((LAS unsigned*)(lds + PARAM_OFF))[threadIdx.x] = ka[threadIdx.x];
      if (threadIdx.x < 2) ((LAS unsigned*)(lds + PARAM_OFF + 512))[threadIdx.x] = 0u; }
    __syncthreads();
    Ctx p; p.lds = lds;
#if MK_ONE_LAUNCH
    const XcdBarrier xbar = xcd_barrier_post((unsigned*)p.ws(), (volatile LAS unsigned*)(lds + PARAM_OFF + 512));
#endif
    const int G = gridDim.x, c = blockIdx.x;
    const int st_hi = p.hi();
    for (int st = p.lo(); st < st_hi; ++st) {
        unsigned char* ws = p.ws();
        int type, l, sub; bool sync;
        decode_step(st, type, l, sub, sync);
        const char* wl = (const char*)(ws + WS_W + (size_t)l * LAYER_W);
        if (type == T_PREP) { for (int rep = 0; rep < REP_PREP; ++rep) phase_prep(p, lds); }
        else if (type == T_NORM) {
            const float* gain = (sub == 0 ? p.in(2) : sub == 1 ? p.in(5) : sub == 2 ? p.in(18) : p.in(23)) + (size_t)l * 1024;
            const bool first = (l == 0 && sub == 0);
            for (int rep = 0; rep < REP_NORM; ++rep) phase_norm(p, first ? p.in(0) : p.out(), gain, first ? p.out() : nullptr);
        } else if (type == T_GBF) {
            pg8::Gemm g; pg8::Sched S; pg8::EpiBf16 E; S.G = G; S.c = c; S.bB = 0; E.sc = 1.0f; S.nM = 1; S.nN = 1;
            if (sub == 0) { g = {(const char*)(ws + WS_MEMN), (const char*)(ws + WS_W + W_KV), 1024, 1024, 1024}; S.kind = 2; S.nwg = 512; S.tA = 256 * 1024 * 2; S.tB = 256 * 1024 * 2; S.ldc = 2048; S.cw = 256; E.O = (bf16_t*)(ws + WS_KV); E.ldc = 2048; }
            else if (sub == 1) { g = {(const char*)(ws + WS_HN), wl + W_IN, 1024, 1024, 1024}; S.kind = 0; S.nM = 256; S.nN = 14; S.nwg = 256 * 14; S.tA = 256 * 1024 * 2; S.tB = 256 * 1024 * 2; S.ldc = DINP; S.cw = 256; E.O = (bf16_t*)(ws + WS_PROJ); E.ldc = DINP; }
            else if (sub == 2) { g = {(const char*)(ws + WS_KV + (size_t)l * 4096 * 2048 * 2), wl + W_Q, 2048, 1024, 256}; S.kind = 3; S.nwg = 256; S.tA = 0; S.tB = 0; S.ldc = 1024; S.cw = 256; E.O = (bf16_t*)(ws + WS_XM); E.ldc = 1024; }
            else if (sub == 3) { g = {wl + W_O, (const char*)(ws + WS_KV + (size_t)l * 4096 * 2048 * 2), 1024, 2048, 256}; S.kind = 4; S.nwg = 256; S.tA = 0; S.tB = 0; S.ldc = 1024; S.cw = 256; E.O = (bf16_t*)(ws + WS_XN); E.ldc = 1024; }
            else { g = {(const char*)(ws + WS_HN), (const char*)(ws + WS_XM), 1024, 1024, 1024}; S.kind = 1; S.nM = 256; S.nN = 4; S.nwg = 1024; S.tA = 256 * 1024 * 2; S.tB = 256 * 1024 * 2; S.bB = (size_t)1024 * 1024 * 2; S.ldc = 1024; S.cw = 256; E.O = (bf16_t*)(ws + WS_PROJ); E.ldc = 1024; E.sc = 0.0625f; }
            pg8::gemm_phase<pg8::EpiBf16>(lds, g, S, E);
        } else if (type == T_GSWI) {
            pg8::Gemm g = {(const char*)(ws + WS_HN), wl + (sub == 0 ? W_GU1 : W_GU2), 1024, 1024, 1024};
            pg8::Sched S; S.kind = 0; S.nM = 256; S.nN = 22; S.nwg = 256 * 22; S.G = G; S.c = c; S.ldc = FF; S.cw = 128; S.tA = 256 * 1024 * 2; S.tB = 256 * 1024 * 2; S.bB = 0;
            pg8::EpiSwi E; E.O = (bf16_t*)(ws + WS_PROJ); E.ldc = FF;
            for (int rep = 0; rep < REP_GSWI; ++rep) pg8::gemm_phase<pg8::EpiSwi>(lds, g, S, E);
        } else if (type == T_GRES) {
            pg8::Gemm g; pg8::Sched S; pg8::EpiRes E; S.kind = 0; S.nM = 256; S.nN = 4; S.nwg = 1024; S.G = G; S.c = c; S.ldc = 1024; S.cw = 256; S.bB = 0; E.X = p.out(); E.sc = 1.0f;
            if (sub == 0 || sub == 3) { g = {(const char*)(ws + WS_PROJ), wl + (sub == 0 ? W_D1 : W_D2), FF, FF, FF}; S.tA = (size_t)256 * FF * 2; S.tB = (size_t)256 * FF * 2; E.sc = 0.5f; }
            else if (sub == 1) { g = {(const char*)(ws + WS_HN), wl + W_OUT, 1024, 1024, 1024}; S.tA = 256 * 1024 * 2; S.tB = 256 * 1024 * 2; }
            else { g = {(const char*)(ws + WS_PROJ), (const char*)(ws + WS_XN), 1024, 1024, 1024}; S.kind = 1; S.tA = 256 * 1024 * 2; S.tB = 256 * 1024 * 2; S.bB = (size_t)1024 * 1024 * 2; }
            pg8::gemm_phase<pg8::EpiRes>(lds, g, S, E);
        } else if (type == T_MIX) { for (int rep = 0; rep < REP_MIX; ++rep) phase_mix(p, l, lds); }
        else if (type == T_SOFTMAX) phase_softmax(p);
        else phase_final(p);
        #if MK_ONE_LAUNCH
        if (sync && st + 1 < st_hi) { for (int rep = 0; rep < REP_SYNC; ++rep) { if (st == 0) cg::this_grid().sync(); else xcd_barrier(xbar); } }
#else
        if (sync && st + 1 < st_hi) cg::this_grid().sync();
#endif
    }
}

extern "C" void kernel_launch(void* const* d_in, const int* in_sizes, int n_in, void* d_out, int out_size, void* d_ws, size_t ws_size, hipStream_t stream) {
    static int grid = 0;
    if (grid == 0) {
        if (n_in != 27 || out_size != TT * DM || ws_size < WS_END) { fprintf(stderr, "kernel_launch: unexpected shapes (n_in %d out %d ws %zu)\n", n_in, out_size, ws_size); grid = -1; return; }
        int dev = 0, cus = 0, per_cu = 0;
        hipGetDevice(&dev); hipDeviceGetAttribute(&cus, hipDeviceAttributeMultiprocessorCount, dev);
        hipFuncSetAttribute((const void*)fwd_kernel, hipFuncAttributeMaxDynamicSharedMemorySize, LDS_BYTES);
        hipOccupancyMaxActiveBlocksPerMultiprocessor(&per_cu, (const void*)fwd_kernel, 512, LDS_BYTES);
        if (per_cu < 1) per_cu = 1;
        grid = cus * per_cu;
        (void)hipGetLastError();
    }
    if (grid < 0) return;
    Params p{};
    for (int i = 0; i < 27; ++i) p.in[i] = (const float*)d_in[i];
    p.out = (float*)d_out; p.ws = (unsigned char*)d_ws;
    for (int d = 0; d < 32; ++d) p.inv_freq[d] = powf(10000.0f, -(float)d / 32.0f);
#if MK_ONE_LAUNCH
    (void)hipMemsetAsync(d_ws, 0, 65536, stream);
    p.lo = 0; p.hi = NSTEPS;
    void* args[] = {&p};
    hipError_t e = hipLaunchCooperativeKernel((const void*)fwd_kernel, dim3(grid), dim3(512), args, LDS_BYTES, stream);
    if (e != hipSuccess) fprintf(stderr, "cooperative launch failed: %s (grid %d)\n", hipGetErrorString(e), grid);
#else
    int lo = 0;
    for (int st = 0; st < NSTEPS; ++st) {
        int type, l, sub; bool sync; decode_step(st, type, l, sub, sync);
        if (sync || st == NSTEPS - 1) { p.lo = lo; p.hi = st + 1; hipLaunchKernelGGL(fwd_kernel, dim3(grid), dim3(512), LDS_BYTES, stream, p); lo = st + 1; }
    }
#endif
}
```

Before: 16.78 ms.

## Fuse RMSNorm into GEMM epilogues via folded gains and per-row partial sums

Result: faster. 16.12 ms (-4.0%).

```diff
diff --git a/kernel.hip b/kernel.hip
--- a/kernel.hip
+++ b/kernel.hip
@@ -41,11 +41,13 @@
 static_assert(W_D2 + 5632 * 1024 == LAYER_W, "weight map");
 constexpr size_t WS_MEMN = 202 * MiB;
 constexpr size_t WS_KV = 234 * MiB;
-constexpr size_t WS_HN = 298 * MiB;
-constexpr size_t WS_PROJ = 426 * MiB;
+constexpr size_t WS_XB = 298 * MiB;
+constexpr size_t WS_Y = 426 * MiB;
+constexpr size_t WS_PROJ = 554 * MiB;
+constexpr size_t WS_RSP = 1002 * MiB;
 constexpr size_t WS_XM = WS_PROJ + 128 * MiB;
 constexpr size_t WS_XN = WS_PROJ + 160 * MiB;
-constexpr size_t WS_END = 874 * MiB;
+constexpr size_t WS_END = 1006 * MiB;
 
 struct Params {
     const float* in[27];
@@ -75,8 +77,8 @@
 __device__ __forceinline__ unsigned pk2(float lo, float hi) { return f2bf(lo) | (f2bf(hi) << 16); }
 __device__ __forceinline__ float bflo(unsigned w) { return __uint_as_float(w << 16); }
 __device__ __forceinline__ float bfhi(unsigned w) { return __uint_as_float(w & 0xffff0000u); }
-__device__ __forceinline__ float sigmoidf_(float x) { return 1.0f / (1.0f + __expf(-x)); }
-__device__ __forceinline__ float siluf_(float x) { return x / (1.0f + __expf(-x)); }
+__device__ __forceinline__ float sigmoidf_(float x) { return __builtin_amdgcn_rcpf(1.0f + __expf(-x)); }
+__device__ __forceinline__ float siluf_(float x) { return x * __builtin_amdgcn_rcpf(1.0f + __expf(-x)); }
 __device__ __forceinline__ float wave_sum(float v) {
 #pragma unroll
     for (int o = 1; o < 64; o <<= 1) v += __shfl_xor(v, o);
@@ -89,7 +91,7 @@
 __host__ __device__ __forceinline__ void stage_rc(int b, int& R, int& C) { const int st = b / 1024, sb = b % 1024, swz = sb ^ (((sb >> 9) & 1) << 5); R = (st >> 1) * 16 + swz / 64; C = (st & 1) * 32 + (swz % 64) / 2; }
 __host__ __device__ __forceinline__ int perm32(int rho) { const int n = rho >> 4, i = rho & 15; return 8 * (i >> 2) + 4 * n + (i & 3); }
 
-struct Unit { size_t offA, offB, offC; };
+struct Unit { size_t offA, offB, offC; int row0, pn; };
 struct Gemm { const char* A; const char* Bt; int lda, ldb, K; };
 
 struct Sched {
@@ -101,15 +103,15 @@
             int wgid = (int)L; { const int q = nwg / NXCD, r = nwg % NXCD, xcd = wgid % NXCD, off = wgid / NXCD; wgid = (xcd < r ? xcd * (q + 1) : r * (q + 1) + (xcd - r) * q) + off; }
             const int nig = WGM * nN, gid = wgid / nig, fm = gid * WGM, gsz = (nM - fm) < WGM ? (nM - fm) : WGM;
             const int pm = fm + ((wgid % nig) % gsz), pn = (wgid % nig) / gsz;
-            u.offA = (size_t)pm * tA; u.offB = (size_t)pn * tB + (kind == 1 ? (size_t)(pm >> 4) * bB : (size_t)0); u.offC = (size_t)pm * 256 * ldc + (size_t)pn * cw;
+            u.offA = (size_t)pm * tA; u.offB = (size_t)pn * tB + (kind == 1 ? (size_t)(pm >> 4) * bB : (size_t)0); u.offC = (size_t)pm * 256 * ldc + (size_t)pn * cw; u.row0 = pm * 256; u.pn = pn;
         } else if (kind == 2) {
-            const int ll = (int)L >> 7, r = (int)L & 127, pm = r >> 3, pn = r & 7;
+            const int ll = (int)L >> 7, r = (int)L & 127, pm = r >> 3, pn = r & 7; u.row0 = 0; u.pn = 0;
             u.offA = (size_t)ll * (4096 * 1024 * 2) + (size_t)pm * tA; u.offB = (size_t)ll * LAYER_W + (size_t)pn * tB; u.offC = (size_t)ll * (4096 * 2048) + (size_t)pm * 256 * 2048 + (size_t)pn * 256;
         } else if (kind == 3) {
-            const int z = (int)L >> 2, pn = (int)L & 3, b = z >> 2, h = z & 3;
+            const int z = (int)L >> 2, pn = (int)L & 3, b = z >> 2, h = z & 3; u.row0 = 0; u.pn = 0;
             u.offA = ((size_t)(b * 256) * 2048 + h * 256) * 2; u.offB = ((size_t)pn * 256 * 1024 + h * 256) * 2; u.offC = (size_t)b * 1024 * 1024 + (size_t)(h * 256) * 1024 + pn * 256;
         } else {
-            const int z = (int)L >> 2, pm = (int)L & 3, b = z >> 2, h = z & 3;
+            const int z = (int)L >> 2, pm = (int)L & 3, b = z >> 2, h = z & 3; u.row0 = 0; u.pn = 0;
             u.offA = ((size_t)pm * 256 * 1024 + h * 256) * 2; u.offB = ((size_t)(b * 256) * 2048 + 1024 + h * 256) * 2; u.offC = (size_t)b * 1024 * 1024 + (size_t)(pm * 256) * 1024 + h * 256;
         }
         return true;
@@ -118,57 +120,82 @@
 
 __device__ __forceinline__ unsigned cvt_pk_bf16(float lo, float hi) { unsigned r; asm volatile("v_cvt_pk_bf16_f32 %0, %1, %2" : "=v"(r) : "v"(lo), "v"(hi)); return r; }
 
+__device__ __forceinline__ float rstd_fin(const f32x4 v) { float s = (v.x + v.y) + (v.z + v.w); s += __shfl_xor(s, 16); s += __shfl_xor(s, 32); return rsqrtf(s * (1.0f / 1024.0f) + EPS); }
+#define ROW_RSTD_ALL(rsp_, row0_, wr_, fr_, fq_, R) \
+    float R##00, R##01, R##02, R##03, R##10, R##11, R##12, R##13; \
+    { const float* _b = (rsp_) + (size_t)((row0_) + (wr_) * 64 + (fr_)) * 16 + 4 * (fq_); \
+      const f32x4 _v00 = *(const f32x4*)(_b), _v01 = *(const f32x4*)(_b + 16 * 16), _v02 = *(const f32x4*)(_b + 32 * 16), _v03 = *(const f32x4*)(_b + 48 * 16); \
+      const f32x4 _v10 = *(const f32x4*)(_b + 128 * 16), _v11 = *(const f32x4*)(_b + 144 * 16), _v12 = *(const f32x4*)(_b + 160 * 16), _v13 = *(const f32x4*)(_b + 176 * 16); \
+      R##00 = rstd_fin(_v00); R##01 = rstd_fin(_v01); R##02 = rstd_fin(_v02); R##03 = rstd_fin(_v03); R##10 = rstd_fin(_v10); R##11 = rstd_fin(_v11); R##12 = rstd_fin(_v12); R##13 = rstd_fin(_v13); }
+#define ROW_RSTD_PICK(R, ai, m) ((ai) == 0 ? ((m) == 0 ? R##00 : (m) == 1 ? R##01 : (m) == 2 ? R##02 : R##03) : ((m) == 0 ? R##10 : (m) == 1 ? R##11 : (m) == 2 ? R##12 : R##13))
 struct EpiBf16 {
     static constexpr bool PERM = true;
-    bf16_t* O; int ldc; float sc;
+    bf16_t* O; int ldc; float sc; const float* rsp;
     __device__ __forceinline__ void operator()(const f32x4 (&acc)[2][2][4][2], const Unit& u, int wr, int wc, int fr, int fq) const {
         bf16_t* base = O + u.offC + (size_t)(wr * 64 + fr) * ldc + wc * 32 + 8 * fq;
+        const bool has = (rsp != nullptr);
+        float r00 = 1.f, r01 = 1.f, r02 = 1.f, r03 = 1.f, r10 = 1.f, r11 = 1.f, r12 = 1.f, r13 = 1.f;
+        if (has) { ROW_RSTD_ALL(rsp, u.row0, wr, fr, fq, rs) r00 = rs00; r01 = rs01; r02 = rs02; r03 = rs03; r10 = rs10; r11 = rs11; r12 = rs12; r13 = rs13; }
 #pragma unroll
         for (int ai = 0; ai < 2; ++ai)
 #pragma unroll
-            for (int m = 0; m < 4; ++m) { bf16_t* rowp = base + (size_t)(ai * HALF + m * 16) * ldc;
-#pragma unroll
-                for (int bj = 0; bj < 2; ++bj) { const f32x4 v0 = acc[ai][bj][m][0] * sc, v1 = acc[ai][bj][m][1] * sc;
+            for (int m = 0; m < 4; ++m) { bf16_t* rowp = base + (size_t)(ai * HALF + m * 16) * ldc; const float s = sc * ROW_RSTD_PICK(r, ai, m);
+#pragma unroll
+                for (int bj = 0; bj < 2; ++bj) { const f32x4 v0 = acc[ai][bj][m][0] * s, v1 = acc[ai][bj][m][1] * s;
                     u32x4 w; w.x = cvt_pk_bf16(v0[0], v0[1]); w.y = cvt_pk_bf16(v0[2], v0[3]); w.z = cvt_pk_bf16(v1[0], v1[1]); w.w = cvt_pk_bf16(v1[2], v1[3]);
                     *(u32x4*)(rowp + bj * HALF) = w; } }
     }
 };
 struct EpiSwi {
     static constexpr bool PERM = true;
-    bf16_t* O; int ldc;
+    bf16_t* O; int ldc; const float* rsp;
     __device__ __forceinline__ void operator()(const f32x4 (&acc)[2][2][4][2], const Unit& u, int wr, int wc, int fr, int fq) const {
         bf16_t* base = O + u.offC + (size_t)(wr * 64 + fr) * ldc + wc * 32 + 8 * fq;
+        ROW_RSTD_ALL(rsp, u.row0, wr, fr, fq, rs)
 #pragma unroll
         for (int ai = 0; ai < 2; ++ai)
 #pragma unroll
-            for (int m = 0; m < 4; ++m) { bf16_t* rowp = base + (size_t)(ai * HALF + m * 16) * ldc;
+            for (int m = 0; m < 4; ++m) { bf16_t* rowp = base + (size_t)(ai * HALF + m * 16) * ldc; const float s = ROW_RSTD_PICK(rs, ai, m);
                 float r[8];
 #pragma unroll
                 for (int n = 0; n < 2; ++n)
 #pragma unroll
-                    for (int e = 0; e < 4; ++e) { const float g = acc[ai][0][m][n][e], up = acc[ai][1][m][n][e]; r[n * 4 + e] = g * __builtin_amdgcn_rcpf(1.0f + __expf(-g)) * up; }
+                    for (int e = 0; e < 4; ++e) { const float g = acc[ai][0][m][n][e] * s, up = acc[ai][1][m][n][e] * s; r[n * 4 + e] = g * __builtin_amdgcn_rcpf(1.0f + __expf(-g)) * up; }
                 u32x4 w; w.x = cvt_pk_bf16(r[0], r[1]); w.y = cvt_pk_bf16(r[2], r[3]); w.z = cvt_pk_bf16(r[4], r[5]); w.w = cvt_pk_bf16(r[6], r[7]);
                 *(u32x4*)rowp = w; }
     }
 };
 struct EpiRes {
-    static constexpr bool PERM = false;
-    float* X; float sc;
+    static constexpr bool PERM = true;
+    float* X; float sc; bf16_t* XB; float* rsp;
     __device__ __forceinline__ void operator()(const f32x4 (&acc)[2][2][4][2], const Unit& u, int wr, int wc, int fr, int fq) const {
-        float* base = X + u.offC + (size_t)(wr * 64 + fr) * 1024 + wc * 32 + 4 * fq;
+        const size_t o0 = u.offC + (size_t)(wr * 64 + fr) * 1024 + wc * 32 + 8 * fq;
+        float* const __restrict__ Xl = X; bf16_t* const __restrict__ XBl = XB; float* const __restrict__ rspl = rsp; const float scl = sc;
 #pragma unroll
         for (int ai = 0; ai < 2; ++ai)
 #pragma unroll
-            for (int m = 0; m < 4; ++m) { float* rowp = base + (size_t)(ai * HALF + m * 16) * 1024;
-#pragma unroll
-                for (int bj = 0; bj < 2; ++bj)
-#pragma unroll
-                    for (int n = 0; n < 2; ++n) { f32x4* q = (f32x4*)(rowp + bj * HALF + n * 16); *q = *q + acc[ai][bj][m][n] * sc; } }
+            for (int mp = 0; mp < 4; mp += 2) {
+                f32x4 xin[2][2][2];
+#pragma unroll
+                for (int mm = 0; mm < 2; ++mm)
+#pragma unroll
+                    for (int bj = 0; bj < 2; ++bj) { const f32x4* q = (const f32x4*)(Xl + o0 + (size_t)(ai * HALF + (mp + mm) * 16) * 1024 + bj * HALF); xin[mm][bj][0] = q[0]; xin[mm][bj][1] = q[1]; }
+#pragma unroll
+                for (int mm = 0; mm < 2; ++mm) { const int m = mp + mm; const size_t o = o0 + (size_t)(ai * HALF + m * 16) * 1024; float ss = 0.f;
+#pragma unroll
+                    for (int bj = 0; bj < 2; ++bj) { f32x4* q = (f32x4*)(Xl + o + bj * HALF);
+                        const f32x4 x0 = xin[mm][bj][0] + acc[ai][bj][m][0] * scl, x1 = xin[mm][bj][1] + acc[ai][bj][m][1] * scl;
+                        q[0] = x0; q[1] = x1;
+                        u32x4 w; w.x = cvt_pk_bf16(x0[0], x0[1]); w.y = cvt_pk_bf16(x0[2], x0[3]); w.z = cvt_pk_bf16(x1[0], x1[1]); w.w = cvt_pk_bf16(x1[2], x1[3]);
+                        *(u32x4*)(XBl + o + bj * HALF) = w;
+                        ss += (x0[0] * x0[0] + x0[1] * x0[1]) + (x0[2] * x0[2] + x0[3] * x0[3]) + (x1[0] * x1[0] + x1[1] * x1[1]) + (x1[2] * x1[2] + x1[3] * x1[3]); }
+                    ss += __shfl_xor(ss, 16); ss += __shfl_xor(ss, 32);
+                    if (fq == 0) rspl[(size_t)(u.row0 + ai * HALF + wr * 64 + m * 16 + fr) * 16 + 4 * u.pn + wc] = ss; } }
     }
 };
 
 template <class Epi>
-__device__ __forceinline__ void gemm_phase(LAS unsigned char* lds, const Gemm g, const Sched& S, const Epi& E) {
+__device__ __forceinline__ void gemm_phase(LAS unsigned char* lds, const Gemm g, const Sched S, const Epi E) {
     const int tid = opaque_tid(), wid = __builtin_amdgcn_readfirstlane(tid >> 6), lane = tid & 63, wr = wid >> 2, wc = wid & 3, fr = lane & 15, fq = lane >> 4;
     const int K = g.K, nt = K / BK;
     unsigned voffA[2], voffB[2];
@@ -255,10 +282,10 @@
 }
 }
 
-__device__ __forceinline__ void transpose_item(const float* W, int K, int N, bf16_t* WT, int out_row0, int k0, int n0, LAS float* scr, int lane) {
+__device__ __forceinline__ void transpose_item(const float* W, const float* gain, int K, int N, bf16_t* WT, int out_row0, int k0, int n0, LAS float* scr, int lane) {
     const int n = n0 + (lane & 31);
 #pragma unroll 8
-    for (int i = 0; i < 32; ++i) { const int kk = 2 * i + (lane >> 5); scr[kk * 33 + (lane & 31)] = (n < N) ? W[(size_t)(k0 + kk) * N + n] : 0.f; }
+    for (int i = 0; i < 32; ++i) { const int kk = 2 * i + (lane >> 5); const float gg = gain ? gain[k0 + kk] : 1.0f; scr[kk * 33 + (lane & 31)] = (n < N) ? W[(size_t)(k0 + kk) * N + n] * gg : 0.f; }
     asm volatile("s_waitcnt lgkmcnt(0)" ::: "memory");
     const int c = lane & 7;
 #pragma unroll
@@ -293,24 +320,24 @@
     for (int it = gw; it < NL * PER_LAYER; it += NGW) {
         const int l = it / PER_LAYER; int r = it % PER_LAYER;
         unsigned char* wl = p.ws() + WS_W + (size_t)l * LAYER_W;
-        const float* W; int K, N, NP; bf16_t* WT; int gu = 0;
-        if (r < I_GU) { W = p.in(3) + (size_t)l * 1024 * 5632; K = 1024; N = 5632; NP = 5632; WT = (bf16_t*)(wl + W_GU1); gu = 1; }
-        else if ((r -= I_GU) < I_GU) { W = p.in(24) + (size_t)l * 1024 * 5632; K = 1024; N = 5632; NP = 5632; WT = (bf16_t*)(wl + W_GU2); gu = 1; }
+        const float* W; const float* gain = nullptr; int K, N, NP; bf16_t* WT; int gu = 0;
+        if (r < I_GU) { W = p.in(3) + (size_t)l * 1024 * 5632; K = 1024; N = 5632; NP = 5632; WT = (bf16_t*)(wl + W_GU1); gu = 1; gain = p.in(2) + l * 1024; }
+        else if ((r -= I_GU) < I_GU) { W = p.in(24) + (size_t)l * 1024 * 5632; K = 1024; N = 5632; NP = 5632; WT = (bf16_t*)(wl + W_GU2); gu = 1; gain = p.in(23) + l * 1024; }
         else if ((r -= I_GU) < I_D) { W = p.in(4) + (size_t)l * 2816 * 1024; K = 2816; N = 1024; NP = 1024; WT = (bf16_t*)(wl + W_D1); }
         else if ((r -= I_D) < I_D) { W = p.in(25) + (size_t)l * 2816 * 1024; K = 2816; N = 1024; NP = 1024; WT = (bf16_t*)(wl + W_D2); }
-        else if ((r -= I_D) < I_IN) { W = p.in(6) + (size_t)l * 1024 * DIN; K = 1024; N = DIN; NP = DINP; WT = (bf16_t*)(wl + W_IN); }
+        else if ((r -= I_D) < I_IN) { W = p.in(6) + (size_t)l * 1024 * DIN; K = 1024; N = DIN; NP = DINP; WT = (bf16_t*)(wl + W_IN); gain = p.in(5) + l * 1024; }
         else if ((r -= I_IN) < I_OUT) { W = p.in(7) + (size_t)l * 1024 * 1024; K = 1024; N = 1024; NP = 1024; WT = (bf16_t*)(wl + W_OUT); }
         else if ((r -= I_OUT) < I_KV) { W = p.in(21) + (size_t)l * 1024 * 2048; K = 1024; N = 2048; NP = 2048; WT = (bf16_t*)(wl + W_KV); }
         else { r -= I_KV; W = p.in(22) + (size_t)l * 1024 * 1024; K = 1024; N = 1024; NP = 1024; WT = (bf16_t*)(wl + W_O); }
         const int nblk = NP / 32, kb = r / nblk, nb = r % nblk, n0 = nb * 32;
         int orow = n0;
         if (gu) { const int f = (n0 < 2816) ? n0 : n0 - 2816; orow = (f >> 7) * 256 + (f & 127) + ((n0 < 2816) ? 0 : 128); }
-        transpose_item(W, K, N, WT, orow, kb * 64, n0, scr, lane);
+        transpose_item(W, gain, K, N, WT, orow, kb * 64, n0, scr, lane);
     }
     const int gt = blockIdx.x * 512 + tid, NGT = gridDim.x * 512;
     for (int i = gt; i < NL * 1024 * 1024 / 4; i += NGT) {
         const int l = i / (1024 * 1024 / 4), e = i % (1024 * 1024 / 4);
-        const f32x4 v = ((const f32x4*)(p.in(20) + (size_t)l * 1024 * 1024))[e];
+        const f32x4 v = ((const f32x4*)(p.in(20) + (size_t)l * 1024 * 1024))[e] * p.in(18)[l * 1024 + (e >> 8)];
         u32x2 o; o.x = pk2(v.x, v.y); o.y = pk2(v.z, v.w);
         ((u32x2*)(p.ws() + WS_W + (size_t)l * LAYER_W + W_Q))[e] = o;
     }
@@ -326,11 +353,20 @@
         rms_row(p.in(1) + (size_t)rr * 1024, p.in(19) + l * 1024, (bf16_t*)(p.ws() + WS_MEMN) + (size_t)m * 1024, nullptr, lane); }
 }
 
-__device__ __forceinline__ void phase_norm(const Ctx p, const float* src, const float* gain, float* copy) {
+__device__ __forceinline__ void phase_init(const Ctx p) {
     const int tid_ = opaque_tid(), lane = tid_ & 63, wave = tid_ >> 6;
     const int gw = blockIdx.x * 8 + wave, NGW = gridDim.x * 8;
-    bf16_t* hn = (bf16_t*)(p.ws() + WS_HN);
-    for (int m = gw; m < TT; m += NGW) rms_row(src + (size_t)m * 1024, gain, hn + (size_t)m * 1024, copy ? copy + (size_t)m * 1024 : nullptr, lane);
+    const float* x = p.in(0); float* out = p.out(); bf16_t* xb = (bf16_t*)(p.ws() + WS_XB); float* rsp = (float*)(p.ws() + WS_RSP);
+    for (int m = gw; m < TT; m += NGW) {
+        const f32x4* xr = (const f32x4*)(x + (size_t)m * 1024) + lane; f32x4* orow = (f32x4*)(out + (size_t)m * 1024) + lane;
+        unsigned long long* o8 = (unsigned long long*)(xb + (size_t)m * 1024) + lane;
+        float s = 0.f;
+#pragma unroll
+        for (int j = 0; j < 4; ++j) { const f32x4 v = xr[64 * j]; s += (v.x * v.x + v.y * v.y) + (v.z * v.z + v.w * v.w); orow[64 * j] = v;
+            o8[64 * j] = (unsigned long long)pk2(v.x, v.y) | ((unsigned long long)pk2(v.z, v.w) << 32); }
+        s = wave_sum(s);
+        if (lane < 16) rsp[(size_t)m * 16 + lane] = (lane == 0) ? s : 0.f;
+    }
 }
 
 __device__ __forceinline__ void phase_final(const Ctx p) {
@@ -427,7 +463,7 @@
     LAS float* G = (LAS float*)(lds + M_G); LAS float* SEG = (LAS float*)(lds + M_SEG); LAS float* CL = (LAS float*)(lds + M_CL); LAS float* RF = (LAS float*)(lds + M_RF);
     LAS float* W2 = (LAS float*)(lds + M_W2); LAS float* BA = (LAS float*)(lds + M_BA);
     const bf16_t* proj = (const bf16_t*)(p.ws() + WS_PROJ) + (size_t)b * SEQ * DINP;
-    bf16_t* Y = (bf16_t*)(p.ws() + WS_HN) + (size_t)b * SEQ * 1024;
+    bf16_t* Y = (bf16_t*)(p.ws() + WS_Y) + (size_t)b * SEQ * 1024;
     const float* rope = (const float*)(p.ws() + WS_ROPE);
     const int gb0 = (MIX == 3) ? 8 * cgp : 4 * cgp, gb1 = (MIX == 0) ? 32 + 4 * cgp : 8 * cgp + 4;
     f32x4 S[4];
@@ -491,14 +527,14 @@
                 float a = BA[gb0 + i];
 #pragma unroll
                 for (int r = 0; r < 16; ++r) a += al[r] * W2[r * 32 + gb0 + i];
-                const float ls = -(fmaxf(-a, 0.f) + logf(1.0f + __expf(-fabsf(a))));
+                const float ls = -(fmaxf(-a, 0.f) + __logf(1.0f + __expf(-fabsf(a))));
                 q[i] = qq[i] * 0.17677669529663687f; k[i] = kk[i]; g[i] = ls * 0.0625f; }
         } else {
             float qq[8], ff[8]; unpack8(r0, qq); unpack8(r1, ff);
 #pragma unroll
             for (int i = 0; i < 8; ++i) {
-                const float sg = 1.0f / (1.0f + __expf(-ff[i])), nsg = 1.0f / (1.0f + __expf(ff[i]));
-                q[i] = siluf_(qq[i]); k[i] = (1.0f - lbv[i]) * nsg; g[i] = logf(lbv[i] + (1.0f - lbv[i]) * sg); }
+                const float sg = __builtin_amdgcn_rcpf(1.0f + __expf(-ff[i])), nsg = 1.0f - sg;
+                q[i] = siluf_(qq[i]); k[i] = (1.0f - lbv[i]) * nsg; g[i] = __logf(lbv[i] + (1.0f - lbv[i]) * sg); }
         }
 #pragma unroll
         for (int gq = 0; gq < NG; ++gq) { const int db = gq ? gb1 : gb0; *(LAS f32x4*)(G + row * PQ + db) = (f32x4){g[4 * gq], g[4 * gq + 1], g[4 * gq + 2], g[4 * gq + 3]}; }
@@ -609,7 +645,7 @@
     LAS float* AA = (LAS float*)(lds + R_AA); LAS float* UU = (LAS float*)(lds + R_UU); LAS float* CW = (LAS float*)(lds + R_CW); LAS float* CB = (LAS float*)(lds + R_CB);
     LAS float* BAv = (LAS float*)(lds + R_BA); LAS float* BXv = (LAS float*)(lds + R_BX); LAS float* LS = (LAS float*)(lds + R_LS);
     const bf16_t* proj = (const bf16_t*)(p.ws() + WS_PROJ) + (size_t)b * SEQ * DINP;
-    bf16_t* Y = (bf16_t*)(p.ws() + WS_HN) + (size_t)b * SEQ * 1024;
+    bf16_t* Y = (bf16_t*)(p.ws() + WS_Y) + (size_t)b * SEQ * 1024;
     LBAR();
     { const float* wa = p.in(10) + ((size_t)l * 4 + n) * 4096; const float* wx = p.in(12) + ((size_t)l * 4 + n) * 4096;
 #pragma unroll
@@ -653,7 +689,7 @@
                 f32x4 av, uv;
 #pragma unroll
                 for (int i = 0; i < 4; ++i) { const float r = sigmoidf_(ar[i] + ba[i]), ig = sigmoidf_(ai[i] + bx[i]);
-                    const float la = r * ls[i]; av[i] = __expf(la); uv[i] = sqrtf(-expm1f(2.0f * la)) * (ig * xc[i]); }
+                    const float la = r * ls[i]; av[i] = __expf(la); uv[i] = __builtin_amdgcn_sqrtf(fmaxf(-expm1f(2.0f * la), 0.f)) * (ig * xc[i]); }
                 *(LAS f32x4*)(AA + t * 64 + e4) = av; *(LAS f32x4*)(UU + t * 64 + e4) = uv; }
         }
         LBAR();
@@ -665,7 +701,7 @@
           float o[8];
 #pragma unroll
           for (int i = 0; i < 8; ++i) { const float x = gv[i], z = 0.7978845608028654f * (x + 0.044715f * x * x * x);
-              const float th = 1.0f - 2.0f / (1.0f + __expf(2.0f * z)); o[i] = UU[row * 64 + cgp * 8 + i] * 0.5f * x * (1.0f + th); }
+              const float th = 1.0f - 2.0f * __builtin_amdgcn_rcpf(1.0f + __expf(2.0f * z)); o[i] = UU[row * 64 + cgp * 8 + i] * 0.5f * x * (1.0f + th); }
           u32x4 wv; wv.x = pk2(o[0], o[1]); wv.y = pk2(o[2], o[3]); wv.z = pk2(o[4], o[5]); wv.w = pk2(o[6], o[7]);
           *(u32x4*)(Y + (size_t)(t0 + row) * 1024 + 256 + n * 64 + cgp * 8) = wv; }
     }
@@ -745,30 +781,27 @@
     __syncthreads();
 }
 
-enum { T_PREP = 0, T_NORM, T_GBF, T_GSWI, T_GRES, T_MIX, T_SOFTMAX, T_FINAL };
-constexpr int NSTEPS = 2 + 16 * NL + 1;
+enum { T_PREP = 0, T_GBF, T_GSWI, T_GRES, T_MIX, T_SOFTMAX, T_FINAL };
+constexpr int SPL = 12;
+constexpr int NSTEPS = 2 + SPL * NL + 1;
 __host__ __device__ __forceinline__ void decode_step(int st, int& type, int& l, int& sub, bool& sync) {
     sync = true; l = 0; sub = 0;
     if (st == 0) { type = T_PREP; return; }
     if (st == 1) { type = T_GBF; sub = 0; return; }
     if (st == NSTEPS - 1) { type = T_FINAL; return; }
-    const int r = (st - 2) & 15; l = (st - 2) >> 4;
+    const int r = (st - 2) % SPL; l = (st - 2) / SPL;
     switch (r) {
-        case 0: type = T_NORM; sub = 0; break;
-        case 1: type = T_GSWI; sub = 0; break;
-        case 2: type = T_GRES; sub = 0; break;
-        case 3: type = T_NORM; sub = 1; break;
-        case 4: type = T_GBF; sub = 1; break;
-        case 5: type = T_MIX; break;
-        case 6: type = T_GRES; sub = 1; break;
-        case 7: type = T_NORM; sub = 2; sync = false; break;
-        case 8: type = T_GBF; sub = 2; sync = false; break;
-        case 9: type = T_GBF; sub = 3; break;
-        case 10: type = T_GBF; sub = 4; break;
-        case 11: type = T_SOFTMAX; break;
-        case 12: type = T_GRES; sub = 2; break;
-        case 13: type = T_NORM; sub = 3; break;
-        case 14: type = T_GSWI; sub = 1; break;
+        case 0: type = T_GSWI; sub = 0; break;
+        case 1: type = T_GRES; sub = 0; break;
+        case 2: type = T_GBF; sub = 1; break;
+        case 3: type = T_MIX; break;
+        case 4: type = T_GRES; sub = 1; sync = false; break;
+        case 5: type = T_GBF; sub = 2; sync = false; break;
+        case 6: type = T_GBF; sub = 3; break;
+        case 7: type = T_GBF; sub = 4; break;
+        case 8: type = T_SOFTMAX; break;
+        case 9: type = T_GRES; sub = 2; break;
+        case 10: type = T_GSWI; sub = 1; break;
         default: type = T_GRES; sub = 3; break;
     }
 }
@@ -791,29 +824,29 @@
         int type, l, sub; bool sync;
         decode_step(st, type, l, sub, sync);
         const char* wl = (const char*)(ws + WS_W + (size_t)l * LAYER_W);
-        if (type == T_PREP) { for (int rep = 0; rep < REP_PREP; ++rep) phase_prep(p, lds); }
-        else if (type == T_NORM) {
-            const float* gain = (sub == 0 ? p.in(2) : sub == 1 ? p.in(5) : sub == 2 ? p.in(18) : p.in(23)) + (size_t)l * 1024;
-            const bool first = (l == 0 && sub == 0);
-            for (int rep = 0; rep < REP_NORM; ++rep) phase_norm(p, first ? p.in(0) : p.out(), gain, first ? p.out() : nullptr);
-        } else if (type == T_GBF) {
-            pg8::Gemm g; pg8::Sched S; pg8::EpiBf16 E; S.G = G; S.c = c; S.bB = 0; E.sc = 1.0f; S.nM = 1; S.nN = 1;
+        if (type == T_PREP) { for (int rep = 0; rep < REP_PREP; ++rep) phase_prep(p, lds); phase_init(p); }
+        else if (type == T_GBF) {
+            pg8::Gemm g; pg8::Sched S; pg8::EpiBf16 E; S.G = G; S.c = c; S.bB = 0; E.sc = 1.0f; E.rsp = nullptr; S.nM = 1; S.nN = 1;
             if (sub == 0) { g = {(const char*)(ws + WS_MEMN), (const char*)(ws + WS_W + W_KV), 1024, 1024, 1024}; S.kind = 2; S.nwg = 512; S.tA = 256 * 1024 * 2; S.tB = 256 * 1024 * 2; S.ldc = 2048; S.cw = 256; E.O = (bf16_t*)(ws + WS_KV); E.ldc = 2048; }
-            else if (sub == 1) { g = {(const char*)(ws + WS_HN), wl + W_IN, 1024, 1024, 1024}; S.kind = 0; S.nM = 256; S.nN = 14; S.nwg = 256 * 14; S.tA = 256 * 1024 * 2; S.tB = 256 * 1024 * 2; S.ldc = DINP; S.cw = 256; E.O = (bf16_t*)(ws + WS_PROJ); E.ldc = DINP; }
+            else if (sub == 1) { E.rsp = (const float*)(ws + WS_RSP); g = {(const char*)(ws + WS_XB), wl + W_IN, 1024, 1024, 1024}; S.kind = 0; S.nM = 256; S.nN = 14; S.nwg = 256 * 14; S.tA = 256 * 1024 * 2; S.tB = 256 * 1024 * 2; S.ldc = DINP; S.cw = 256; E.O = (bf16_t*)(ws + WS_PROJ); E.ldc = DINP; }
             else if (sub == 2) { g = {(const char*)(ws + WS_KV + (size_t)l * 4096 * 2048 * 2), wl + W_Q, 2048, 1024, 256}; S.kind = 3; S.nwg = 256; S.tA = 0; S.tB = 0; S.ldc = 1024; S.cw = 256; E.O = (bf16_t*)(ws + WS_XM); E.ldc = 1024; }
             else if (sub == 3) { g = {wl + W_O, (const char*)(ws + WS_KV + (size_t)l * 4096 * 2048 * 2), 1024, 2048, 256}; S.kind = 4; S.nwg = 256; S.tA = 0; S.tB = 0; S.ldc = 1024; S.cw = 256; E.O = (bf16_t*)(ws + WS_XN); E.ldc = 1024; }
-            else { g = {(const char*)(ws + WS_HN), (const char*)(ws + WS_XM), 1024, 1024, 1024}; S.kind = 1; S.nM = 256; S.nN = 4; S.nwg = 1024; S.tA = 256 * 1024 * 2; S.tB = 256 * 1024 * 2; S.bB = (size_t)1024 * 1024 * 2; S.ldc = 1024; S.cw = 256; E.O = (bf16_t*)(ws + WS_PROJ); E.ldc = 1024; E.sc = 0.0625f; }
+            else { E.rsp = (const float*)(ws + WS_RSP); g = {(const char*)(ws + WS_XB), (const char*)(ws + WS_XM), 1024, 1024, 1024}; S.kind = 1; S.nM = 256; S.nN = 4; S.nwg = 1024; S.tA = 256 * 1024 * 2; S.tB = 256 * 1024 * 2; S.bB = (size_t)1024 * 1024 * 2; S.ldc = 1024; S.cw = 256; E.O = (bf16_t*)(ws + WS_PROJ); E.ldc = 1024; E.sc = 0.0625f; }
             pg8::gemm_phase<pg8::EpiBf16>(lds, g, S, E);
         } else if (type == T_GSWI) {
-            pg8::Gemm g = {(const char*)(ws + WS_HN), wl + (sub == 0 ? W_GU1 : W_GU2), 1024, 1024, 1024};
+            pg8::Gemm g = {(const char*)(ws + WS_XB), wl + (sub == 0 ? W_GU1 : W_GU2), 1024, 1024, 1024};
             pg8::Sched S; S.kind = 0; S.nM = 256; S.nN = 22; S.nwg = 256 * 22; S.G = G; S.c = c; S.ldc = FF; S.cw = 128; S.tA = 256 * 1024 * 2; S.tB = 256 * 1024 * 2; S.bB = 0;
-            pg8::EpiSwi E; E.O = (bf16_t*)(ws + WS_PROJ); E.ldc = FF;
+            pg8::EpiSwi E; E.O = (bf16_t*)(ws + WS_PROJ); E.ldc = FF; E.rsp = (const float*)(ws + WS_RSP);
             for (int rep = 0; rep < REP_GSWI; ++rep) pg8::gemm_phase<pg8::EpiSwi>(lds, g, S, E);
         } else if (type == T_GRES) {
-            pg8::Gemm g; pg8::Sched S; pg8::EpiRes E; S.kind = 0; S.nM = 256; S.nN = 4; S.nwg = 1024; S.G = G; S.c = c; S.ldc = 1024; S.cw = 256; S.bB = 0; E.X = p.out(); E.sc = 1.0f;
-            if (sub == 0 || sub == 3) { g = {(const char*)(ws + WS_PROJ), wl + (sub == 0 ? W_D1 : W_D2), FF, FF, FF}; S.tA = (size_t)256 * FF * 2; S.tB = (size_t)256 * FF * 2; E.sc = 0.5f; }
-            else if (sub == 1) { g = {(const char*)(ws + WS_HN), wl + W_OUT, 1024, 1024, 1024}; S.tA = 256 * 1024 * 2; S.tB = 256 * 1024 * 2; }
-            else { g = {(const char*)(ws + WS_PROJ), (const char*)(ws + WS_XN), 1024, 1024, 1024}; S.kind = 1; S.tA = 256 * 1024 * 2; S.tB = 256 * 1024 * 2; S.bB = (size_t)1024 * 1024 * 2; }
+            const bool dn = (sub == 0 || sub == 3);
+            const int kk = dn ? FF : 1024;
+            const char* ga = (const char*)(ws + (sub == 1 ? WS_Y : WS_PROJ));
+            const char* gb = dn ? wl + (sub == 0 ? W_D1 : W_D2) : (sub == 1 ? wl + W_OUT : (const char*)(ws + WS_XN));
+            const pg8::Gemm g = {ga, gb, kk, kk, kk};
+            pg8::Sched S; S.kind = (sub == 2) ? 1 : 0; S.nM = 256; S.nN = 4; S.nwg = 1024; S.G = G; S.c = c; S.ldc = 1024; S.cw = 256; S.bB = (sub == 2) ? (size_t)1024 * 1024 * 2 : (size_t)0;
+            S.tA = (size_t)256 * kk * 2; S.tB = (size_t)256 * kk * 2;
+            const pg8::EpiRes E = {p.out(), dn ? 0.5f : 1.0f, (bf16_t*)(ws + WS_XB), (float*)(ws + WS_RSP)};
             pg8::gemm_phase<pg8::EpiRes>(lds, g, S, E);
         } else if (type == T_MIX) { for (int rep = 0; rep < REP_MIX; ++rep) phase_mix(p, l, lds); }
         else if (type == T_SOFTMAX) phase_softmax(p);
```
